# Kernel optimization log

Measured on AMD Instinct MI355X. Metric: run time of the kernel, lower is better.

Reference implementation:

```python
"""One inference step of a single-layer hybrid streaming encoder (chunk-causal, CHUNK = 64 frames).

Layer l:
  h = RMSNorm(x); z = h @ w_in   (one combined input projection, columns partitioned as
      [MLA q-latent | MLA kv-latent | MLA rotary key | GLA q | GLA k | GLA v | GLA decay low-rank |
       GLA output gate | merge gate MLA | merge gate GLA])
  branch A: multi-head latent attention (low-rank q, compressed KV latent, decoupled rotary key,
            per-head QK RMS-norm, block-causal chunk mask), output width MLA_HEADS*MLA_V = D_MODEL
  branch B: gated linear attention (per-key-dim data-dependent decay, per-token causal recurrence,
            evaluated blockwise), per-head RMS-norm and swish output gate, width GLA_HEADS*GLA_DV = D_MODEL
  x = x + (sigmoid(gate_mla) * A + sigmoid(gate_gla) * B) @ w_o
  x = x + relu(RMSNorm(x) @ w_up)^2 @ w_down

Inputs:
  x_prompt        (BATCH, SEQ, D_MODEL)          first SEQ frames of BATCH new streams, positions 0..SEQ-1
  x_sample        (DEC_BATCH, DEC_SEQ, D_MODEL)  next frames of DEC_BATCH running streams, positions PAST_LEN..
  cache_mla_ckv   (DEPTH, DEC_BATCH, PAST_LEN, MLA_KV_RANK)  normalised KV latents of the past frames
  cache_mla_krope (DEPTH, DEC_BATCH, PAST_LEN, MLA_ROPE)     rotated decoupled keys of the past frames
  state_gla       (DEPTH, DEC_BATCH, GLA_HEADS, GLA_DK, GLA_DV)  GLA recurrent state
  weights, each with a leading DEPTH axis.
Returns the tuple
  (y_prompt (BATCH, SEQ, D_MODEL), y_sample (DEC_BATCH, DEC_SEQ, D_MODEL),
   new_ckv_prompt (DEPTH, BATCH, SEQ, MLA_KV_RANK), new_krope_prompt (DEPTH, BATCH, SEQ, MLA_ROPE),
   new_state_gla_prompt (DEPTH, BATCH, GLA_HEADS, GLA_DK, GLA_DV),
   new_ckv_sample (DEPTH, DEC_BATCH, DEC_SEQ, MLA_KV_RANK), new_krope_sample (DEPTH, DEC_BATCH, DEC_SEQ, MLA_ROPE),
   new_state_gla_sample (DEPTH, DEC_BATCH, GLA_HEADS, GLA_DK, GLA_DV)).
"""
import jax, jax.numpy as jnp
from jax import lax
import numpy as np

D_MODEL = 2048
BATCH = 1
SEQ = 8192
DEPTH = 1
DEC_BATCH = 16
DEC_SEQ = 16
PAST_LEN = 2048

CHUNK = 64
EPS = 1e-6
MLA_HEADS = 16
MLA_Q_RANK = 512
MLA_KV_RANK = 512
MLA_NOPE = 128
MLA_ROPE = 64
MLA_V = 128
MLA_QK_DIM = MLA_NOPE + MLA_ROPE
MLA_SCALE = MLA_QK_DIM ** -0.5
ROPE_THETA = 10000.0
Q_BLOCK = 128
GLA_HEADS = 4
GLA_DK = 256
GLA_DV = 512
GLA_GATE_RANK = 16
GLA_TAU = 16.0
GLA_BLOCK = 16
D_FF = 4 * D_MODEL
D_IN = (MLA_Q_RANK + MLA_KV_RANK + MLA_ROPE + 2 * GLA_HEADS * GLA_DK + 2 * GLA_HEADS * GLA_DV
        + GLA_GATE_RANK + 2 * D_MODEL)


def rmsnorm(x, g):
    xf = x.astype(jnp.float32)
    inv = lax.rsqrt(jnp.mean(xf * xf, axis=-1, keepdims=True) + EPS)
    return (xf * inv * g.astype(jnp.float32)).astype(x.dtype)


def rope(x, pos):
    half = MLA_ROPE // 2
    freqs = jnp.power(ROPE_THETA, -jnp.arange(half, dtype=jnp.float32) / half)
    ang = pos[:, None] * freqs[None, :]
    shape = (ang.shape[0],) + (1,) * (x.ndim - 3) + (half,)
    cos = jnp.cos(ang).reshape(shape)
    sin = jnp.sin(ang).reshape(shape)
    xf = x.astype(jnp.float32)
    x1, x2 = xf[..., :half], xf[..., half:]
    return jnp.concatenate([x1 * cos - x2 * sin, x2 * cos + x1 * sin], axis=-1).astype(x.dtype)


def _front(x, pos, norm_g, w_in, q_norm_g, w_uq, kv_norm_g, gq_n, gq_r, gk_n, gk_r, w_a2, b_a):
    B, T, _ = x.shape
    f32 = jnp.float32
    h = rmsnorm(x, norm_g)
    z = h @ w_in
    gk_w, gv_w = GLA_HEADS * GLA_DK, GLA_HEADS * GLA_DV
    points = [int(p) for p in np.cumsum([MLA_Q_RANK, MLA_KV_RANK, MLA_ROPE, gk_w, gk_w, gv_w,
                                         GLA_GATE_RANK, gv_w, D_MODEL])]
    (q_lat, kv_lat, k_rope_raw, g_q, g_k, g_v, a_lr, out_gate, gate_mla, gate_gla) = jnp.split(z, points, axis=-1)
    q = jnp.einsum('btc,chd->bthd', rmsnorm(q_lat, q_norm_g), w_uq)
    q_nope = q[..., :MLA_NOPE].astype(f32)
    q_rope = rope(q[..., MLA_NOPE:], pos).astype(f32)
    ss = jnp.sum(q_nope * q_nope, -1, keepdims=True) + jnp.sum(q_rope * q_rope, -1, keepdims=True)
    inv_q = lax.rsqrt(ss / MLA_QK_DIM + EPS)
    qn = (q_nope * inv_q * (gq_n * gk_n).astype(f32) * MLA_SCALE).astype(x.dtype)
    qr = (q_rope * inv_q * jnp.tile((gq_r * gk_r).astype(f32), 2) * MLA_SCALE).astype(x.dtype)
    ckv = rmsnorm(kv_lat, kv_norm_g)
    krope = rope(k_rope_raw, pos)
    gla_q = g_q.reshape(B, T, GLA_HEADS, GLA_DK) * (GLA_DK ** -0.5)
    gla_k = g_k.reshape(B, T, GLA_HEADS, GLA_DK)
    gla_v = g_v.reshape(B, T, GLA_HEADS, GLA_DV)
    log_a = (jax.nn.log_sigmoid((a_lr @ w_a2 + b_a).astype(f32)) / GLA_TAU).reshape(B, T, GLA_HEADS, GLA_DK)
    return (qn, qr, ckv, krope, gla_q, gla_k, gla_v, log_a, out_gate, gate_mla, gate_gla)


def _mla_keys(ckv, krope, w_ukv):
    kv = jnp.einsum('bsc,chd->bshd', ckv, w_ukv)
    kn, v = kv[..., :MLA_NOPE], kv[..., MLA_NOPE:]
    knf = kn.astype(jnp.float32)
    krf = krope.astype(jnp.float32)
    ss = jnp.sum(knf * knf, -1) + jnp.sum(krf * krf, -1)[..., None]
    inv_k = lax.rsqrt(ss / MLA_QK_DIM + EPS)
    return kn, v, jnp.swapaxes(inv_k, 1, 2)


def _attend(qn, qr, kn, kr, v, inv_k, mask):
    s = (jnp.einsum('bqhd,bkhd->bhqk', qn, kn, preferred_element_type=jnp.float32)
         + jnp.einsum('bqhr,bkr->bhqk', qr, kr, preferred_element_type=jnp.float32))
    s = s * inv_k[:, :, None, :].astype(jnp.float32)
    if mask is not None:
        s = jnp.where(mask, s, -jnp.inf)
    p = jax.nn.softmax(s, axis=-1).astype(v.dtype)
    return jnp.einsum('bhqk,bkhd->bqhd', p, v)


def _mla_prompt_attention(qn, qr, kn, kr, v, inv_k):
    B, T, H, _ = qn.shape
    key_chunk = jnp.arange(T) // CHUNK

    def block(i):
        q0 = i * Q_BLOCK
        qn_b = lax.dynamic_slice_in_dim(qn, q0, Q_BLOCK, axis=1)
        qr_b = lax.dynamic_slice_in_dim(qr, q0, Q_BLOCK, axis=1)
        q_chunk = (q0 + jnp.arange(Q_BLOCK)) // CHUNK
        mask = key_chunk[None, :] <= q_chunk[:, None]
        return _attend(qn_b, qr_b, kn, kr, v, inv_k, mask)

    out = lax.map(block, jnp.arange(T // Q_BLOCK))
    return jnp.moveaxis(out, 0, 1).reshape(B, T, H * MLA_V)


def _gla_chunked(q, k, v, log_a, s0):
    B, T, H, DK = q.shape
    DV = v.shape[-1]
    L = GLA_BLOCK
    n = -(-T // L)
    pad = n * L - T
    f32 = jnp.float32

    def prep(a):
        a = jnp.pad(a.astype(f32), ((0, 0), (0, pad), (0, 0), (0, 0)))
        return a.reshape(B, n, L, H, a.shape[-1])

    qb, kb, vb, lab = prep(q), prep(k), prep(v), prep(log_a)
    b = jnp.cumsum(lab, axis=2)
    q_t = qb * jnp.exp(b)
    k_t = kb * jnp.exp(-b)
    b_end = b[:, :, -1]
    k_end = kb * jnp.exp(b_end[:, :, None] - b)
    tril = jnp.tril(jnp.ones((L, L), dtype=bool))
    A = jnp.where(tril, jnp.einsum('bnqhd,bnkhd->bnhqk', q_t, k_t), 0.0)
    o_intra = jnp.einsum('bnhqk,bnkhe->bnqhe', A, vb)

    def step(S, xs):
        q_n, k_n, v_n, be_n = xs
        o = jnp.einsum('blhd,bhde->blhe', q_n, S)
        S = S * jnp.exp(be_n)[..., None] + jnp.einsum('blhd,blhe->bhde', k_n, v_n)
        return S, o

    xs = (jnp.moveaxis(q_t, 1, 0), jnp.moveaxis(k_end, 1, 0), jnp.moveaxis(vb, 1, 0), jnp.moveaxis(b_end, 1, 0))
    s_fin, o_inter = lax.scan(step, s0.astype(f32), xs)
    o = o_intra + jnp.moveaxis(o_inter, 0, 1)
    return o.reshape(B, n * L, H, DV)[:, :T], s_fin


def _back(x, o_mla, o_gla, out_gate, gate_mla, gate_gla, gla_norm_g, w_o, norm_ffn_g, w_up, w_down):
    B, T, _ = x.shape
    o_gla = rmsnorm(o_gla, gla_norm_g).astype(x.dtype).reshape(B, T, GLA_HEADS * GLA_DV) * jax.nn.silu(out_gate)
    mixed = jax.nn.sigmoid(gate_mla) * o_mla + jax.nn.sigmoid(gate_gla) * o_gla
    x = x + mixed @ w_o
    h = rmsnorm(x, norm_ffn_g)
    return x + jnp.square(jax.nn.relu(h @ w_up)) @ w_down


def setup_inputs(seed: int = 0) -> dict:
    key = jax.random.key(seed)
    ks = jax.random.split(key, 22)
    f32 = jnp.float32

    def nrm(k, shape, scale=1.0):
        return jax.random.normal(k, shape, f32) * scale

    def gain(k, n):
        return 1.0 + 0.01 * jax.random.normal(k, (DEPTH, n), f32)

    return {
        "x_prompt": nrm(ks[0], (BATCH, SEQ, D_MODEL)),
        "x_sample": nrm(ks[1], (DEC_BATCH, DEC_SEQ, D_MODEL)),
        "cache_mla_ckv": nrm(ks[2], (DEPTH, DEC_BATCH, PAST_LEN, MLA_KV_RANK)),
        "cache_mla_krope": nrm(ks[3], (DEPTH, DEC_BATCH, PAST_LEN, MLA_ROPE)),
        "state_gla": nrm(ks[4], (DEPTH, DEC_BATCH, GLA_HEADS, GLA_DK, GLA_DV)),
        "norm_mix_g": gain(ks[5], D_MODEL),
        "w_in": nrm(ks[6], (DEPTH, D_MODEL, D_IN), D_MODEL ** -0.5),
        "mla_q_norm_g": gain(ks[7], MLA_Q_RANK),
        "mla_w_uq": nrm(ks[8], (DEPTH, MLA_Q_RANK, MLA_HEADS, MLA_QK_DIM), MLA_Q_RANK ** -0.5),
        "mla_kv_norm_g": gain(ks[9], MLA_KV_RANK),
        "mla_w_ukv": nrm(ks[10], (DEPTH, MLA_KV_RANK, MLA_HEADS, MLA_NOPE + MLA_V), MLA_KV_RANK ** -0.5),
        "mla_q_gain_nope": gain(ks[11], MLA_NOPE),
        "mla_q_gain_rope": gain(ks[12], MLA_ROPE // 2),
        "mla_k_gain_nope": gain(ks[13], MLA_NOPE),
        "mla_k_gain_rope": gain(ks[14], MLA_ROPE // 2),
        "gla_w_a2": nrm(ks[15], (DEPTH, GLA_GATE_RANK, GLA_HEADS * GLA_DK), GLA_GATE_RANK ** -0.5),
        "gla_b_a": nrm(ks[16], (DEPTH, GLA_HEADS * GLA_DK), 0.1),
        "gla_norm_g": gain(ks[17], GLA_DV),
        "w_o": nrm(ks[18], (DEPTH, D_MODEL, D_MODEL), D_MODEL ** -0.5),
        "norm_ffn_g": gain(ks[19], D_MODEL),
        "ffn_w_up": nrm(ks[20], (DEPTH, D_MODEL, D_FF), D_MODEL ** -0.5),
        "ffn_w_down": nrm(ks[21], (DEPTH, D_FF, D_MODEL), D_FF ** -0.5),
    }


def reference(x_prompt, x_sample, cache_mla_ckv, cache_mla_krope, state_gla,
              norm_mix_g, w_in, mla_q_norm_g, mla_w_uq, mla_kv_norm_g, mla_w_ukv,
              mla_q_gain_nope, mla_q_gain_rope, mla_k_gain_nope, mla_k_gain_rope,
              gla_w_a2, gla_b_a, gla_norm_g, w_o, norm_ffn_g, ffn_w_up, ffn_w_down):
    past_len = cache_mla_ckv.shape[2]
    pos_p = jnp.arange(x_prompt.shape[1], dtype=jnp.float32)
    pos_s = past_len + jnp.arange(x_sample.shape[1], dtype=jnp.float32)
    xp, xs = x_prompt, x_sample
    ckv_p, kr_p, st_p, ckv_s, kr_s, st_s = [], [], [], [], [], []
    for l in range(DEPTH):
        front_w = (norm_mix_g[l], w_in[l], mla_q_norm_g[l], mla_w_uq[l], mla_kv_norm_g[l],
                   mla_q_gain_nope[l], mla_q_gain_rope[l], mla_k_gain_nope[l], mla_k_gain_rope[l],
                   gla_w_a2[l], gla_b_a[l])
        back_w = (gla_norm_g[l], w_o[l], norm_ffn_g[l], ffn_w_up[l], ffn_w_down[l])

        qn, qr, ckv, kr, gq, gk, gv, la, og, gm, gg = _front(xp, pos_p, *front_w)
        kn, v, inv_k = _mla_keys(ckv, kr, mla_w_ukv[l])
        o_mla = _mla_prompt_attention(qn, qr, kn, kr, v, inv_k)
        s0 = jnp.zeros((xp.shape[0], GLA_HEADS, GLA_DK, GLA_DV), jnp.float32)
        o_gla, s_new = _gla_chunked(gq, gk, gv, la, s0)
        xp_next = _back(xp, o_mla, o_gla, og, gm, gg, *back_w)
        ckv_p.append(ckv)
        kr_p.append(kr)
        st_p.append(s_new.astype(xp.dtype))
        xp = xp_next

        qn, qr, ckv, kr, gq, gk, gv, la, og, gm, gg = _front(xs, pos_s, *front_w)
        ckv_all = jnp.concatenate([cache_mla_ckv[l], ckv], axis=1)
        kr_all = jnp.concatenate([cache_mla_krope[l], kr], axis=1)
        kn, v, inv_k = _mla_keys(ckv_all, kr_all, mla_w_ukv[l])
        o_mla = _attend(qn, qr, kn, kr_all, v, inv_k, None).reshape(xs.shape[0], xs.shape[1], MLA_HEADS * MLA_V)
        o_gla, s_new = _gla_chunked(gq, gk, gv, la, state_gla[l])
        xs_next = _back(xs, o_mla, o_gla, og, gm, gg, *back_w)
        ckv_s.append(ckv)
        kr_s.append(kr)
        st_s.append(s_new.astype(state_gla.dtype))
        xs = xs_next
    return (xp, xs, jnp.stack(ckv_p), jnp.stack(kr_p), jnp.stack(st_p),
            jnp.stack(ckv_s), jnp.stack(kr_s), jnp.stack(st_s))
```

## Files before the change

kernel.hip:

```cpp
#include <hip/hip_runtime.h>
#include <hip/hip_bf16.h>
#include <cstdio>
#include <cstdint>

#define LAS __attribute__((address_space(3)))
#define GAS __attribute__((address_space(1)))
typedef unsigned short bf16_t;
typedef short bf16x8 __attribute__((ext_vector_type(8)));
typedef short s16x4 __attribute__((ext_vector_type(4)));
typedef float f32x4 __attribute__((ext_vector_type(4)));
typedef float f32x2 __attribute__((ext_vector_type(2)));
typedef float f32x16 __attribute__((ext_vector_type(16)));
typedef unsigned u32x4 __attribute__((ext_vector_type(4)));
typedef unsigned u32x2 __attribute__((ext_vector_type(2)));

constexpr int DM = 2048, SEQ = 8192, NSAMP = 256, NTOK = 8448, NZ = 11520, DFF = 8192, DIN = 11344;
constexpr int NH = 16, QKD = 192, NOPE = 128, ROPE = 64, VD = 128, QR = 512, KVR = 512;
constexpr int GH = 4, GDK = 256, GDV = 512, GC = 256, NCH = 32;
constexpr int PAST = 2048, NKEY = 2064, NKP = 2304, DQC = 640, DECB = 16, DECS = 16;
constexpr float EPS = 1e-6f;
constexpr float LOG2E = 1.4426950408889634f;
constexpr float MLA_SCALE = 0.07216878364870322f;

constexpr size_t MiB = 1u << 20;
constexpr size_t WS_CTL = 0, CTL_BYTES = 1 * MiB;
constexpr size_t WS_FSM = 1 * MiB;
constexpr size_t WS_WSM = 7 * MiB;
constexpr size_t WS_ZL = 30 * MiB, WS_ZM = 47 * MiB, WS_ZQK = 52 * MiB, WS_ZV = 85 * MiB, WS_ZOG = 118 * MiB, WS_ZGM = 151 * MiB, WS_ZGG = 184 * MiB;
constexpr size_t WS_R1 = 217 * MiB, WS_R2 = 267 * MiB, WS_R3 = 300 * MiB, WS_R4 = 345 * MiB, WS_R5 = 381 * MiB, WS_END = 413 * MiB;
constexpr size_t F_SSQ_QL = 0, F_SSQ_KV = 8448, F_SSQ_X1 = 16896, F_KRSS = 25344, F_SSQ_QH = 33792, F_SSQ_K = F_SSQ_QH + 135168, F_SSQ_OG = F_SSQ_K + 135168,
                 F_KNSS_C = F_SSQ_OG + 33792, F_KRSS_C = F_KNSS_C + 589824, F_GAMMA = F_KRSS_C + 36864, F_ZERO_END = F_GAMMA, F_ROPE = F_GAMMA + 32768, F_END = F_ROPE + 524288;
static_assert(F_END * 4 <= 6 * MiB, "FSM");
constexpr size_t W_UQ = 0, W_UKVG = W_UQ + 3072 * 512, W_KNP = W_UKVG + 4096 * 512, W_VP = W_KNP + 2048 * 512, W_KNABS = W_VP + 2048 * 512, W_O = W_KNABS + 16 * 512 * 256, W_END = W_O + 2048 * 2048;
static_assert(W_END * 2 <= 23 * MiB, "WSM");
constexpr size_t O_Y = 0, O_CKVP = 17301504, O_KRP = 21495808, O_STP = 22020096, O_CKVS = 22544384, O_KRS = 22675456, O_STS = 22691840, O_END = 31080448;

#define RLX_AGENT __ATOMIC_RELAXED, __HIP_MEMORY_SCOPE_AGENT
__device__ __forceinline__ unsigned cvt_pk_bf16(float lo, float hi) { unsigned r; asm volatile("v_cvt_pk_bf16_f32 %0, %1, %2" : "=v"(r) : "v"(lo), "v"(hi)); return r; }
__device__ __forceinline__ float bf2f(unsigned short b) { return __uint_as_float(((unsigned)b) << 16); }
__device__ __forceinline__ float bflo(unsigned w) { return __uint_as_float(w << 16); }
__device__ __forceinline__ float bfhi(unsigned w) { return __uint_as_float(w & 0xffff0000u); }
__device__ __forceinline__ unsigned short f2bf(float f) { return (unsigned short)(cvt_pk_bf16(f, 0.f) & 0xffffu); }
__device__ __forceinline__ float sigmoidf_(float x) { return 1.f / (1.f + __expf(-x)); }
__device__ __forceinline__ float wave_sum(float v) {
#pragma unroll
    for (int o = 1; o < 64; o <<= 1) v += __shfl_xor(v, o);
    return v;
}
__device__ __forceinline__ float wave_max(float v) {
#pragma unroll
    for (int o = 1; o < 64; o <<= 1) v = fmaxf(v, __shfl_xor(v, o));
    return v;
}

#define XB_TMO      128
#define XB_XCNT(j)  (256  + 64 * (j))
#define XB_XSUB(j)  (1280 + 64 * (j))
#define XB_XGEN(j)  (2304 + 64 * (j))
#define XB_TOP      3328
#define XB_TOPGEN   3392
#define XCD_BAR_WORDS 3456
#define XB_SPIN_CAP (1u << 22)
__device__ __forceinline__ unsigned xb_ld(unsigned* p)              { return __hip_atomic_load(p, __ATOMIC_RELAXED, __HIP_MEMORY_SCOPE_AGENT); }
__device__ __forceinline__ unsigned xb_add(unsigned* p, unsigned v) { return __hip_atomic_fetch_add(p, v, __ATOMIC_RELAXED, __HIP_MEMORY_SCOPE_AGENT); }
__device__ __forceinline__ unsigned xb_xcc_id() { return (unsigned)__builtin_amdgcn_s_getreg((3 << 11) | 20) & 0xFu; }
#define XB_SPIN(cond, bar) do { unsigned _sp = 0; while (cond) { __builtin_amdgcn_s_sleep(1); \
    if ((++_sp & 255u) == 0u) { if (xb_ld(&(bar)[XB_TMO])) break; if (_sp > XB_SPIN_CAP) { atomicAdd(&(bar)[XB_TMO], 1u); break; } } } } while (0)
struct XcdBarrier { unsigned* bar; unsigned x; volatile LAS unsigned* st; };
__device__ __forceinline__ XcdBarrier xcd_barrier_post(unsigned* bar, volatile LAS unsigned* st) {
    XcdBarrier b; b.bar = bar; b.x = xb_xcc_id(); b.st = st;
    if (threadIdx.x == 0) (void)xb_add(&bar[XB_XCNT(b.x)], 1u);
    return b;
}
__device__ __forceinline__ void xcd_barrier_complete(unsigned* bar, unsigned x, unsigned& nloc, unsigned& nx) {
    const unsigned G = gridDim.x * gridDim.y * gridDim.z;
    unsigned sum, cnt, mine, sp = 0u;
    for (;;) {
        sum = 0u; cnt = 0u; mine = 0u;
#pragma unroll
        for (unsigned j = 0; j < 16; ++j) { const unsigned c = xb_ld(&bar[XB_XCNT(j)]); sum += c; cnt += (c > 0u) ? 1u : 0u; mine = (j == x) ? c : mine; }
        if (sum == G) break;
        __builtin_amdgcn_s_sleep(1);
        if ((++sp & 255u) == 0u) { if (xb_ld(&bar[XB_TMO])) break; if (sp > XB_SPIN_CAP) { atomicAdd(&bar[XB_TMO], 1u); break; } }
    }
    nloc = mine > 0u ? mine : 1u; nx = cnt > 0u ? cnt : 1u;
}
__device__ __forceinline__ void xcd_barrier(const XcdBarrier& b) {
    asm volatile("s_waitcnt vmcnt(0)" ::: "memory");
    __syncthreads();
    if (threadIdx.x == 0) {
        unsigned* bar = b.bar;
        __builtin_amdgcn_s_waitcnt(0);
        unsigned nloc = b.st[0], nx = b.st[1];
        if (nloc == 0u) { xcd_barrier_complete(bar, b.x, nloc, nx); b.st[0] = nloc; b.st[1] = nx; }
        const unsigned old = xb_add(&bar[XB_XSUB(b.x)], 1u);
        const unsigned gen = old / nloc;
        if (old + 1u == (gen + 1u) * nloc) {
            __builtin_amdgcn_fence(__ATOMIC_RELEASE, "agent");
            asm volatile("s_waitcnt vmcnt(0)" ::: "memory");
            const unsigned og = xb_add(&bar[XB_TOP], 1u);
            const unsigned tg = og / nx;
            if (og + 1u == (tg + 1u) * nx) xb_add(&bar[XB_TOPGEN], 1u);
            else XB_SPIN(xb_ld(&bar[XB_TOPGEN]) == tg, bar);
            __builtin_amdgcn_fence(__ATOMIC_ACQUIRE, "agent");
            xb_add(&bar[XB_XGEN(b.x)], 1u);
            asm volatile("s_waitcnt vmcnt(0)" ::: "memory");
        } else {
            XB_SPIN(xb_ld(&bar[XB_XGEN(b.x)]) == gen, bar);
            __builtin_amdgcn_fence(__ATOMIC_ACQUIRE, "agent");
            asm volatile("s_waitcnt vmcnt(0)" ::: "memory");
        }
    }
    __syncthreads();
}

constexpr int RING_BYTES = 131072, LDSCTL_OFF = RING_BYTES, MISC_OFF = LDSCTL_OFF + 320, LDS_BYTES = 147456;

struct Frame {
    LAS unsigned char* lds; unsigned char* ws; float* out; const float* const* in;
    int tid, lane, wave, vcu, G;
};

namespace pg8 {
constexpr int BM = 256, BK = 64, HALF = 128, HTB = HALF * BK * 2, STAGE_BYTES = 8 * HTB;
__device__ __forceinline__ int lds_byte(int r, int c) { const int st = (r >> 4) * 2 + (c >> 5), rr = r & 15, cc = c & 31, ob = rr * 64 + cc * 2; return st * 1024 + (ob ^ (((ob >> 9) & 1) << 5)); }
__device__ __forceinline__ void stage_rc(int b, int& R, int& C) { const int st = b / 1024, sb = b % 1024, swz = sb ^ (((sb >> 9) & 1) << 5); R = (st >> 1) * 16 + swz / 64; C = (st & 1) * 32 + (swz % 64) / 2; }
__device__ __forceinline__ int perm32(int rho) { const int n = rho >> 4, i = rho & 15; return 8 * (i >> 2) + 4 * n + (i & 3); }

struct GUnit { const char* A; const char* B; ptrdiff_t dA, dB; int pm, pn, aux; };
struct GCfg { unsigned lda, ldb; int nt, t1; };

typedef f32x4 Acc[2][2][4][2];

template <class Epi, class Sched>
__device__ __forceinline__ void gemm_phase(LAS unsigned char* lds, const GCfg g, const Sched& S, const Epi& E) {
    int tid_ = threadIdx.x; asm volatile("" : "+v"(tid_));
    const int tid = tid_, wid = __builtin_amdgcn_readfirstlane(tid >> 6), lane = tid & 63, wr = wid >> 2, wc = wid & 3, fr = lane & 15, fq = lane >> 4;
    const int nt = g.nt, t1 = g.t1;
    unsigned voffA[2], voffB[2];
#pragma unroll
    for (int i = 0; i < 2; ++i) { int R, C; stage_rc(tid * 16 + i * 8192, R, C); const int Rb = (R & ~31) + perm32(R & 31);
        voffA[i] = (unsigned)R * g.lda + (unsigned)C * 2u; voffB[i] = (unsigned)Rb * g.ldb + (unsigned)C * 2u; }
    const size_t kstep = (size_t)(BK * 2);
    const size_t hstepA = (size_t)HALF * g.lda, hstepB = (size_t)HALF * g.ldb;
    const unsigned ldsw = (unsigned)wid * 1024u;
    const int aoff = lds_byte(wr * 64 + fr, fq * 8), boff = lds_byte(wc * 32 + fr, fq * 8);
#define PG8_SA(b, h) (((b) * 2 + (h)) * HTB)
#define PG8_SB(b, h) ((4 + (b) * 2 + (h)) * HTB)
#define PG8_STAGE(bufoff, gbase, voff) do { _Pragma("unroll") for (int _i = 0; _i < 2; ++_i) \
        __builtin_amdgcn_global_load_lds((const unsigned*)((const char*)(gbase) + (voff)[_i]), (LAS unsigned*)(lds + (bufoff) + ldsw + _i * 8192), 16, 0, 0); } while (0)
#define PG8_LDA(dst, b, h) do { _Pragma("unroll") for (int m = 0; m < 4; ++m) _Pragma("unroll") for (int k = 0; k < 2; ++k) dst[m][k] = *(const LAS bf16x8*)(lds + PG8_SA(b, h) + aoff + m * 2048 + k * 1024); } while (0)
#define PG8_LDB(dst, b, h) do { _Pragma("unroll") for (int n = 0; n < 2; ++n) _Pragma("unroll") for (int k = 0; k < 2; ++k) dst[n][k] = *(const LAS bf16x8*)(lds + PG8_SB(b, h) + boff + n * 2048 + k * 1024); } while (0)
#define PG8_MMA(ai, bj, At, Bt) do { __builtin_amdgcn_s_setprio(1); _Pragma("unroll") for (int m = 0; m < 4; ++m) _Pragma("unroll") for (int n = 0; n < 2; ++n) _Pragma("unroll") for (int k = 0; k < 2; ++k) \
        acc[ai][bj][m][n] = __builtin_amdgcn_mfma_f32_16x16x32_bf16(Bt[n][k], At[m][k], acc[ai][bj][m][n], 0, 0, 0); __builtin_amdgcn_s_setprio(0); } while (0)
#define PG8_WAIT_V(n) asm volatile("s_waitcnt vmcnt(" #n ")" ::: "memory")
#define PG8_WAIT_L(n) asm volatile("s_waitcnt lgkmcnt(" #n ")" ::: "memory")
#define PG8_BAR __builtin_amdgcn_s_barrier()
#define PG8_SCHED __builtin_amdgcn_sched_barrier(0)
#define PG8_APTR(u, t) ((u).A + (ptrdiff_t)(t) * (ptrdiff_t)kstep + (((t) >= t1) ? (u).dA : (ptrdiff_t)0))
#define PG8_BPTR(u, t) ((u).B + (ptrdiff_t)(t) * (ptrdiff_t)kstep + (((t) >= t1) ? (u).dB : (ptrdiff_t)0))
    GUnit cur, nxt; int ui = 0;
    if (!S.next(0, cur)) return;
    Acc acc;
#pragma unroll
    for (int a = 0; a < 2; ++a)
#pragma unroll
        for (int b = 0; b < 2; ++b)
#pragma unroll
            for (int m = 0; m < 4; ++m)
#pragma unroll
                for (int n = 0; n < 2; ++n) acc[a][b][m][n] = (f32x4){0.f, 0.f, 0.f, 0.f};
    bf16x8 At[4][2], B0[2][2], B1[2][2];
    {
        const char* cA = cur.A; const char* cB = cur.B;
        PG8_STAGE(PG8_SB(0, 0), cB, voffB); PG8_STAGE(PG8_SB(0, 1), cB + hstepB, voffB); PG8_STAGE(PG8_SA(0, 0), cA, voffA); PG8_STAGE(PG8_SA(0, 1), cA + hstepA, voffA);
        if (wr == 1) PG8_BAR;
        PG8_WAIT_V(2); PG8_BAR;
        PG8_STAGE(PG8_SB(1, 0), cB + kstep, voffB); PG8_STAGE(PG8_SA(1, 0), cA + kstep, voffA); PG8_STAGE(PG8_SB(1, 1), cB + hstepB + kstep, voffB);
        PG8_WAIT_V(6); PG8_BAR;
    }
    for (;;) {
        const bool has_next = S.next(ui + 1, nxt);
        if (!has_next) nxt = cur;
        for (int t = 0; t < nt; t += 2) {
            const bool last = (t == nt - 2);
            const char* a1 = PG8_APTR(cur, t + 1);
            const char* a2 = last ? nxt.A : PG8_APTR(cur, t + 2); const char* b2 = last ? nxt.B : PG8_BPTR(cur, t + 2);
            const char* a3 = last ? nxt.A + kstep : PG8_APTR(cur, t + 3); const char* b3 = last ? nxt.B + kstep : PG8_BPTR(cur, t + 3);
            PG8_LDB(B0, 0, 0); PG8_LDB(B1, 0, 1); PG8_SCHED; PG8_LDA(At, 0, 0); PG8_STAGE(PG8_SA(1, 1), a1 + hstepA, voffA);
            PG8_WAIT_V(8); PG8_WAIT_L(0); PG8_BAR; PG8_MMA(0, 0, At, B0); PG8_MMA(0, 1, At, B1); PG8_BAR; PG8_SCHED;
            PG8_LDA(At, 0, 1); PG8_STAGE(PG8_SB(0, 0), b2, voffB); PG8_STAGE(PG8_SB(0, 1), b2 + hstepB, voffB); PG8_STAGE(PG8_SA(0, 0), a2, voffA);
            PG8_WAIT_V(8); PG8_WAIT_L(0); PG8_BAR; PG8_MMA(1, 0, At, B0); PG8_MMA(1, 1, At, B1); PG8_BAR; PG8_SCHED;
            PG8_LDB(B0, 1, 0); PG8_LDB(B1, 1, 1); PG8_SCHED; PG8_LDA(At, 1, 0); PG8_STAGE(PG8_SA(0, 1), a2 + hstepA, voffA);
            PG8_WAIT_V(8); PG8_WAIT_L(0); PG8_BAR; PG8_MMA(0, 0, At, B0); PG8_MMA(0, 1, At, B1); PG8_BAR; PG8_SCHED;
            PG8_LDA(At, 1, 1); PG8_STAGE(PG8_SB(1, 0), b3, voffB); PG8_STAGE(PG8_SB(1, 1), b3 + hstepB, voffB); PG8_STAGE(PG8_SA(1, 0), a3, voffA);
            PG8_WAIT_V(8); PG8_WAIT_L(0); PG8_BAR; PG8_MMA(1, 0, At, B0); PG8_MMA(1, 1, At, B1); PG8_BAR; PG8_SCHED;
        }
        if (wr == 0) PG8_BAR;
        { int fr_ = fr, fq_ = fq; asm volatile("" : "+v"(fr_), "+v"(fq_));
          E(acc, cur, wr, wc, fr_, fq_); }
        if (!has_next) break;
#pragma unroll
        for (int a = 0; a < 2; ++a)
#pragma unroll
            for (int b = 0; b < 2; ++b)
#pragma unroll
                for (int m = 0; m < 4; ++m)
#pragma unroll
                    for (int n = 0; n < 2; ++n) acc[a][b][m][n] = (f32x4){0.f, 0.f, 0.f, 0.f};
        cur = nxt; ++ui;
        if (wr == 1) PG8_BAR;
    }
    PG8_WAIT_V(0);
    PG8_BAR;
#undef PG8_SA
#undef PG8_SB
#undef PG8_STAGE
#undef PG8_LDA
#undef PG8_LDB
#undef PG8_MMA
#undef PG8_WAIT_V
#undef PG8_WAIT_L
#undef PG8_BAR
#undef PG8_SCHED
#undef PG8_APTR
#undef PG8_BPTR
}

__device__ __forceinline__ void tile_of(int L, int nM, int nN, int& pm, int& pn) {
    const int nig = 8 * nN, gid = L / nig, fm = gid * 8, gsz = (nM - fm) < 8 ? (nM - fm) : 8, r = L % nig;
    pm = fm + r % gsz; pn = r / gsz;
}
}

enum { M_INPROJ = 0, M_QUP, M_KVUP, M_CNORM, M_QABS, M_S, M_PC, M_O, M_GLA_A, M_GLA_DS, M_GLA_O, M_WO, M_UP, M_DOWN };

struct EP { unsigned char* ws; float* out; const float* xp; const float* xs; };

__device__ __forceinline__ u32x4 pack8(const f32x4 v0, const f32x4 v1) {
    u32x4 w; w.x = cvt_pk_bf16(v0[0], v0[1]); w.y = cvt_pk_bf16(v0[2], v0[3]); w.z = cvt_pk_bf16(v1[0], v1[1]); w.w = cvt_pk_bf16(v1[2], v1[3]); return w;
}
__device__ __forceinline__ float sumsq8(const f32x4 a, const f32x4 b) {
    return (a[0] * a[0] + a[1] * a[1]) + (a[2] * a[2] + a[3] * a[3]) + (b[0] * b[0] + b[1] * b[1]) + (b[2] * b[2] + b[3] * b[3]);
}
__device__ __forceinline__ float red_fq(float s) { s += __shfl_xor(s, 16); s += __shfl_xor(s, 32); return s; }

template <int MODE> struct Epi {
    EP p;
    __device__ __forceinline__ void operator()(const pg8::Acc& acc, const pg8::GUnit& u, int wr, int wc, int fr, int fq) const {
        unsigned char* ws = p.ws;
        float* fsm = (float*)(ws + WS_FSM);
        const int rt0 = wr * 64 + fr;
        const int ct0 = wc * 32 + 8 * fq;
        if constexpr (MODE == M_INPROJ) {
            const int pn = u.pn; bf16_t* base; int ld;
            if (pn < 4) { base = (bf16_t*)(ws + WS_ZL) + pn * 256; ld = 1024; }
            else if (pn < 12) { base = (bf16_t*)(ws + WS_ZQK) + (pn - 4) * 256; ld = 2048; }
            else if (pn < 20) { base = (bf16_t*)(ws + WS_ZV) + (pn - 12) * 256; ld = 2048; }
            else if (pn < 28) { base = (bf16_t*)(ws + WS_ZOG) + (pn - 20) * 256; ld = 2048; }
            else if (pn < 36) { base = (bf16_t*)(ws + WS_ZGM) + (pn - 28) * 256; ld = 2048; }
            else if (pn < 44) { base = (bf16_t*)(ws + WS_ZGG) + (pn - 36) * 256; ld = 2048; }
            else { base = (bf16_t*)(ws + WS_ZM); ld = 256; }
            float* ssq = fsm + (pn < 2 ? F_SSQ_QL : F_SSQ_KV);
#pragma unroll
            for (int ai = 0; ai < 2; ++ai)
#pragma unroll
                for (int m = 0; m < 4; ++m) {
                    const int row = u.pm * 256 + rt0 + ai * 128 + m * 16;
                    bf16_t* rowp = base + (size_t)row * ld + ct0;
                    *(u32x4*)(rowp) = pack8(acc[ai][0][m][0], acc[ai][0][m][1]);
                    *(u32x4*)(rowp + 128) = pack8(acc[ai][1][m][0], acc[ai][1][m][1]);
                    if (pn < 4) {
                        float s = sumsq8(acc[ai][0][m][0], acc[ai][0][m][1]) + sumsq8(acc[ai][1][m][0], acc[ai][1][m][1]);
                        s = red_fq(s);
                        if (fq == 0) atomicAdd(ssq + row, s);
                    }
                }
        } else if constexpr (MODE == M_QUP) {
            bf16_t* Qp = (bf16_t*)(ws + WS_R1);
            float* ssq = fsm + F_SSQ_QH;
#pragma unroll
            for (int bj = 0; bj < 2; ++bj) {
                const int c = u.pn * 256 + bj * 128 + ct0, h = c / 192, j = c - h * 192;
                const int hw = (u.pn * 256 + bj * 128 + wc * 32) / 192;
#pragma unroll
                for (int ai = 0; ai < 2; ++ai)
#pragma unroll
                    for (int m = 0; m < 4; ++m) {
                        const int row = u.pm * 256 + rt0 + ai * 128 + m * 16;
                        *(u32x4*)(Qp + ((size_t)h * NTOK + row) * 192 + j) = pack8(acc[ai][bj][m][0], acc[ai][bj][m][1]);
                        float s = red_fq(sumsq8(acc[ai][bj][m][0], acc[ai][bj][m][1]));
                        if (fq == 0) atomicAdd(ssq + (size_t)row * 16 + hw, s);
                    }
            }
        } else if constexpr (MODE == M_KVUP) {
            bf16_t* Kp = (bf16_t*)(p.out + O_Y); bf16_t* Vp = (bf16_t*)(ws + WS_R2);
            const float* ssq_kv = fsm + F_SSQ_KV; float* ssq_k = fsm + F_SSQ_K;
            const int h = u.pn;
#pragma unroll
            for (int ai = 0; ai < 2; ++ai)
#pragma unroll
                for (int m = 0; m < 4; ++m) {
                    const int row = u.pm * 256 + rt0 + ai * 128 + m * 16;
                    const float inv = rsqrtf(ssq_kv[row] * (1.f / 512.f) + EPS);
                    const f32x4 k0 = acc[ai][0][m][0] * inv, k1 = acc[ai][0][m][1] * inv, v0 = acc[ai][1][m][0] * inv, v1 = acc[ai][1][m][1] * inv;
                    if (row < SEQ) {
                        *(u32x4*)(Kp + ((size_t)h * SEQ + row) * 192 + ct0) = pack8(k0, k1);
                        *(u32x4*)(Vp + ((size_t)h * SEQ + row) * 128 + ct0) = pack8(v0, v1);
                    }
                    float s = red_fq(sumsq8(k0, k1));
                    if (fq == 0) atomicAdd(ssq_k + (size_t)row * 16 + h, s);
                }
        } else if constexpr (MODE == M_CNORM) {
            float* knss = fsm + F_KNSS_C;
#pragma unroll
            for (int bj = 0; bj < 2; ++bj)
#pragma unroll
                for (int ai = 0; ai < 2; ++ai)
#pragma unroll
                    for (int m = 0; m < 4; ++m) {
                        const int row = u.pm * 256 + rt0 + ai * 128 + m * 16;
                        float s = red_fq(sumsq8(acc[ai][bj][m][0], acc[ai][bj][m][1]));
                        if (fq == 0) atomicAdd(knss + (size_t)row * 16 + u.pn * 2 + bj, s);
                    }
        } else if constexpr (MODE == M_QABS) {
            bf16_t* Qcat = (bf16_t*)(p.out + O_Y) + 48 * MiB / 2;
            const int h = u.aux;
#pragma unroll
            for (int ai = 0; ai < 2; ++ai)
#pragma unroll
                for (int m = 0; m < 4; ++m) {
                    const int r = rt0 + ai * 128 + m * 16, b = r >> 4, q = r & 15;
                    bf16_t* rowp = Qcat + ((size_t)b * 256 + h * 16 + q) * DQC + u.pn * 256 + ct0;
                    *(u32x4*)(rowp) = pack8(acc[ai][0][m][0], acc[ai][0][m][1]);
                    *(u32x4*)(rowp + 128) = pack8(acc[ai][1][m][0], acc[ai][1][m][1]);
                }
        } else if constexpr (MODE == M_S) {
            float* Sb = p.out + O_Y;
            const float* knss = fsm + F_KNSS_C; const float* krss = fsm + F_KRSS_C;
            const int b = u.aux;
#pragma unroll
            for (int ai = 0; ai < 2; ++ai)
#pragma unroll
                for (int m = 0; m < 4; ++m) {
                    const int r = rt0 + ai * 128 + m * 16, h = r >> 4;
#pragma unroll
                    for (int bj = 0; bj < 2; ++bj) {
                        const int k = u.pn * 256 + bj * 128 + ct0;
                        const size_t kr = (size_t)b * NKP + k;
                        f32x4 o0, o1;
#pragma unroll
                        for (int i = 0; i < 4; ++i) {
                            o0[i] = acc[ai][bj][m][0][i] * rsqrtf((knss[(kr + i) * 16 + h] + krss[kr + i]) * (1.f / 192.f) + EPS);
                            o1[i] = acc[ai][bj][m][1][i] * rsqrtf((knss[(kr + 4 + i) * 16 + h] + krss[kr + 4 + i]) * (1.f / 192.f) + EPS);
                        }
                        float* dst = Sb + ((size_t)b * 256 + r) * NKP + k;
                        *(f32x4*)dst = o0; *(f32x4*)(dst + 4) = o1;
                        asm volatile("" ::: "memory");
                    }
                }
        } else if constexpr (MODE == M_PC) {
            float* PCp = (float*)(ws + WS_R1);
            const int b = u.aux >> 2, ks = u.aux & 3;
#pragma unroll
            for (int ai = 0; ai < 2; ++ai)
#pragma unroll
                for (int m = 0; m < 4; ++m) {
                    const int r = rt0 + ai * 128 + m * 16, h = r >> 4, q = r & 15;
                    float* rowp = PCp + (((size_t)ks * 16 + h) * 256 + b * 16 + q) * 512 + u.pn * 256 + ct0;
#pragma unroll
                    for (int bj = 0; bj < 2; ++bj) { *(f32x4*)(rowp + bj * 128) = acc[ai][bj][m][0]; *(f32x4*)(rowp + bj * 128 + 4) = acc[ai][bj][m][1]; }
                }
        } else if constexpr (MODE == M_O) {
            bf16_t* Zgm = (bf16_t*)(ws + WS_ZGM);
            const int h = u.aux, bj = h & 1;
#pragma unroll
            for (int ai = 0; ai < 2; ++ai)
#pragma unroll
                for (int m = 0; m < 4; ++m) {
                    const int r = rt0 + ai * 128 + m * 16;
                    bf16_t* gp = Zgm + (size_t)(SEQ + r) * 2048 + h * 128 + ct0;
                    const u32x4 g = *(const u32x4*)gp;
                    const f32x4 a0 = bj ? acc[ai][1][m][0] : acc[ai][0][m][0], a1 = bj ? acc[ai][1][m][1] : acc[ai][0][m][1];
                    f32x4 o0, o1;
                    o0[0] = a0[0] * sigmoidf_(bflo(g.x)); o0[1] = a0[1] * sigmoidf_(bfhi(g.x)); o0[2] = a0[2] * sigmoidf_(bflo(g.y)); o0[3] = a0[3] * sigmoidf_(bfhi(g.y));
                    o1[0] = a1[0] * sigmoidf_(bflo(g.z)); o1[1] = a1[1] * sigmoidf_(bfhi(g.z)); o1[2] = a1[2] * sigmoidf_(bflo(g.w)); o1[3] = a1[3] * sigmoidf_(bfhi(g.w));
                    *(u32x4*)gp = pack8(o0, o1);
                }
        } else if constexpr (MODE == M_GLA_A) {
            bf16_t* Am = (bf16_t*)(ws + WS_ZQK) + (size_t)u.aux * 65536;
#pragma unroll
            for (int ai = 0; ai < 2; ++ai)
#pragma unroll
                for (int m = 0; m < 4; ++m) {
                    const int t = rt0 + ai * 128 + m * 16;
#pragma unroll
                    for (int bj = 0; bj < 2; ++bj) {
                        const int s0 = bj * 128 + ct0;
                        f32x4 a0 = acc[ai][bj][m][0], a1 = acc[ai][bj][m][1];
#pragma unroll
                        for (int i = 0; i < 4; ++i) { if (s0 + i > t) a0[i] = 0.f; if (s0 + 4 + i > t) a1[i] = 0.f; }
                        *(u32x4*)(Am + (size_t)t * 256 + s0) = pack8(a0, a1);
                        asm volatile("" ::: "memory");
                    }
                }
        } else if constexpr (MODE == M_GLA_DS) {
            bf16_t* dS = (bf16_t*)(ws + WS_R1) + (size_t)u.aux * 131072;
#pragma unroll
            for (int ai = 0; ai < 2; ++ai)
#pragma unroll
                for (int m = 0; m < 4; ++m) {
                    const int e = u.pm * 256 + rt0 + ai * 128 + m * 16;
                    bf16_t* rowp = dS + (size_t)e * 256 + ct0;
                    *(u32x4*)(rowp) = pack8(acc[ai][0][m][0], acc[ai][0][m][1]);
                    *(u32x4*)(rowp + 128) = pack8(acc[ai][1][m][0], acc[ai][1][m][1]);
                }
        } else if constexpr (MODE == M_GLA_O) {
            bf16_t* Zv = (bf16_t*)(ws + WS_ZV); float* ssq = fsm + F_SSQ_OG;
            const int h = u.aux >> 5, c = u.aux & 31;
#pragma unroll
            for (int ai = 0; ai < 2; ++ai)
#pragma unroll
                for (int m = 0; m < 4; ++m) {
                    const int t = c * 256 + rt0 + ai * 128 + m * 16;
                    bf16_t* rowp = Zv + (size_t)t * 2048 + h * 512 + u.pn * 256 + ct0;
                    *(u32x4*)(rowp) = pack8(acc[ai][0][m][0], acc[ai][0][m][1]);
                    *(u32x4*)(rowp + 128) = pack8(acc[ai][1][m][0], acc[ai][1][m][1]);
                    float s = red_fq(sumsq8(acc[ai][0][m][0], acc[ai][0][m][1]) + sumsq8(acc[ai][1][m][0], acc[ai][1][m][1]));
                    if (fq == 0) atomicAdd(ssq + (size_t)t * 4 + h, s);
                }
        } else if constexpr (MODE == M_WO) {
            float* Y = p.out + O_Y; bf16_t* x1b = (bf16_t*)(ws + WS_R2); float* ssq = fsm + F_SSQ_X1;
#pragma unroll
            for (int ai = 0; ai < 2; ++ai)
#pragma unroll
                for (int m = 0; m < 4; ++m) {
                    const int row = u.pm * 256 + rt0 + ai * 128 + m * 16;
                    const float* xr = (row < SEQ ? p.xp + (size_t)row * DM : p.xs + (size_t)(row - SEQ) * DM) + u.pn * 256 + ct0;
                    float s = 0.f;
#pragma unroll
                    for (int bj = 0; bj < 2; ++bj) {
                        const f32x4 x0 = *(const f32x4*)(xr + bj * 128) + acc[ai][bj][m][0], x1 = *(const f32x4*)(xr + bj * 128 + 4) + acc[ai][bj][m][1];
                        float* yp = Y + (size_t)row * DM + u.pn * 256 + bj * 128 + ct0;
                        *(f32x4*)yp = x0; *(f32x4*)(yp + 4) = x1;
                        *(u32x4*)(x1b + (size_t)row * DM + u.pn * 256 + bj * 128 + ct0) = pack8(x0, x1);
                        s += sumsq8(x0, x1);
                    }
                    s = red_fq(s);
                    if (fq == 0) atomicAdd(ssq + row, s);
                }
        } else if constexpr (MODE == M_UP) {
            bf16_t* Hb = (bf16_t*)(ws + WS_ZL); const float* ssq = fsm + F_SSQ_X1;
#pragma unroll
            for (int ai = 0; ai < 2; ++ai)
#pragma unroll
                for (int m = 0; m < 4; ++m) {
                    const int row = u.pm * 256 + rt0 + ai * 128 + m * 16;
                    const float inv2 = 1.f / (ssq[row] * (1.f / 2048.f) + EPS);
#pragma unroll
                    for (int bj = 0; bj < 2; ++bj) {
                        f32x4 a0 = acc[ai][bj][m][0], a1 = acc[ai][bj][m][1];
#pragma unroll
                        for (int i = 0; i < 4; ++i) { const float r0 = fmaxf(a0[i], 0.f), r1 = fmaxf(a1[i], 0.f); a0[i] = r0 * r0 * inv2; a1[i] = r1 * r1 * inv2; }
                        *(u32x4*)(Hb + (size_t)row * DFF + u.pn * 256 + bj * 128 + ct0) = pack8(a0, a1);
                    }
                }
        } else if constexpr (MODE == M_DOWN) {
            float* Y = p.out + O_Y;
#pragma unroll
            for (int ai = 0; ai < 2; ++ai)
#pragma unroll
                for (int m = 0; m < 4; ++m) {
                    const int row = u.pm * 256 + rt0 + ai * 128 + m * 16;
#pragma unroll
                    for (int bj = 0; bj < 2; ++bj) {
                        float* yp = Y + (size_t)row * DM + u.pn * 256 + bj * 128 + ct0;
                        const f32x4 y0 = *(const f32x4*)yp + acc[ai][bj][m][0], y1 = *(const f32x4*)(yp + 4) + acc[ai][bj][m][1];
                        *(f32x4*)yp = y0; *(f32x4*)(yp + 4) = y1;
                    }
                }
        }
    }
};

template <int MODE> struct Sched {
    unsigned char* ws; float* out; int G, c, n;
    __device__ __forceinline__ bool next(int i, pg8::GUnit& u) const {
        const int L = i * G + c; if (L >= n) return false;
        u.dA = 0; u.dB = 0; u.aux = 0;
        if constexpr (MODE == M_INPROJ) {
            pg8::tile_of(L, 33, 45, u.pm, u.pn);
            u.A = (const char*)(ws + WS_R2) + (size_t)u.pm * 256 * 4096; u.B = (const char*)(ws + WS_R1) + (size_t)u.pn * 256 * 4096;
        } else if constexpr (MODE == M_QUP) {
            pg8::tile_of(L, 33, 12, u.pm, u.pn);
            u.A = (const char*)(ws + WS_ZL) + (size_t)u.pm * 256 * 2048; u.B = (const char*)(ws + WS_WSM) + (W_UQ + (size_t)u.pn * 256 * 512) * 2;
        } else if constexpr (MODE == M_KVUP) {
            pg8::tile_of(L, 33, 16, u.pm, u.pn);
            u.A = (const char*)(ws + WS_ZL) + (size_t)u.pm * 256 * 2048 + 1024; u.B = (const char*)(ws + WS_WSM) + (W_UKVG + (size_t)u.pn * 256 * 512) * 2;
        } else if constexpr (MODE == M_CNORM) {
            pg8::tile_of(L, 144, 8, u.pm, u.pn);
            u.A = (const char*)(ws + WS_R3) + (size_t)u.pm * 256 * (DQC * 2); u.B = (const char*)(ws + WS_WSM) + (W_KNP + (size_t)u.pn * 256 * 512) * 2;
        } else if constexpr (MODE == M_QABS) {
            const int h = L >> 1; u.pm = 0; u.pn = L & 1; u.aux = h;
            u.A = (const char*)(out + O_Y) + 53 * MiB + (size_t)h * 256 * 512; u.B = (const char*)(ws + WS_WSM) + (W_KNABS + ((size_t)h * 512 + u.pn * 256) * 256) * 2;
        } else if constexpr (MODE == M_S) {
            const int b = L / 9; u.pm = 0; u.pn = L - b * 9; u.aux = b;
            u.A = (const char*)(out + O_Y) + 48 * MiB + (size_t)b * 256 * (DQC * 2); u.B = (const char*)(ws + WS_R3) + ((size_t)b * NKP + u.pn * 256) * (DQC * 2);
        } else if constexpr (MODE == M_PC) {
            const int b = L / 6, r = L - b * 6, ks = r >> 1; u.pm = 0; u.pn = r & 1; u.aux = b * 4 + ks;
            u.A = (const char*)(ws + WS_R5) + ((size_t)b * 256 * NKP + ks * 768) * 2; u.B = (const char*)(ws + WS_R4) + (((size_t)b * 512 + u.pn * 256) * NKP + ks * 768) * 2;
        } else if constexpr (MODE == M_O) {
            const int h = L; u.pm = 0; u.pn = 0; u.aux = h;
            u.A = (const char*)(ws + WS_ZQK) + 16 * MiB + (size_t)h * 256 * 1024; u.B = (const char*)(ws + WS_WSM) + (W_VP + (size_t)(h & ~1) * 128 * 512) * 2;
        } else if constexpr (MODE == M_GLA_A) {
            u.pm = 0; u.pn = 0; u.aux = L;
            u.A = (const char*)(ws + WS_ZL) + (size_t)L * 131072; u.B = (const char*)(ws + WS_R5) + (size_t)L * 131072;
        } else if constexpr (MODE == M_GLA_DS) {
            const int hc = L >> 1; u.pm = L & 1; u.pn = 0; u.aux = hc;
            u.A = (const char*)(out + O_STS) + ((size_t)hc * 512 + u.pm * 256) * 512; u.B = (const char*)(ws + WS_R5) + 16 * MiB + (size_t)hc * 131072;
        } else if constexpr (MODE == M_GLA_O) {
            const int hc = L >> 1; u.pm = 0; u.pn = L & 1; u.aux = hc;
            u.A = (const char*)(ws + WS_ZQK) + (size_t)hc * 131072; u.B = (const char*)(out + O_STS) + ((size_t)hc * 512 + u.pn * 256) * 512;
            { const char* A2 = (const char*)(ws + WS_ZL) + (size_t)hc * 131072; const char* B2 = (const char*)(ws + WS_R2) + ((size_t)hc * 512 + u.pn * 256) * 512;
              u.dA = (A2 - 4 * 128) - u.A; u.dB = (B2 - 4 * 128) - u.B; }
        } else if constexpr (MODE == M_WO) {
            pg8::tile_of(L, 33, 8, u.pm, u.pn);
            u.A = (const char*)(ws + WS_ZOG) + (size_t)u.pm * 256 * 4096; u.B = (const char*)(ws + WS_WSM) + (W_O + (size_t)u.pn * 256 * 2048) * 2;
        } else if constexpr (MODE == M_UP) {
            pg8::tile_of(L, 33, 32, u.pm, u.pn);
            u.A = (const char*)(ws + WS_R2) + (size_t)u.pm * 256 * 4096; u.B = (const char*)(ws + WS_R1) + (size_t)u.pn * 256 * 4096;
        } else if constexpr (MODE == M_DOWN) {
            pg8::tile_of(L, 33, 8, u.pm, u.pn);
            u.A = (const char*)(ws + WS_ZL) + (size_t)u.pm * 256 * 16384; u.B = (const char*)(ws + WS_R3) + (size_t)u.pn * 256 * 16384;
        }
        return true;
    }
};

template <int MODE>
__device__ __forceinline__ void run_gemm(Frame& F, const EP& ep, int n_units, unsigned lda, unsigned ldb, int nt, int t1, int& rot) {
    Sched<MODE> S; S.ws = F.ws; S.out = F.out; S.G = F.G; S.c = (F.vcu + F.G - rot) % F.G; S.n = n_units;
    Epi<MODE> E; E.p = ep;
    pg8::GCfg g; g.lda = lda; g.ldb = ldb; g.nt = nt; g.t1 = t1;
    pg8::gemm_phase<Epi<MODE>, Sched<MODE>>(F.lds, g, S, E);
    rot = (rot + n_units) % F.G;
}

namespace att {
constexpr int NW = 8, QBLK = 32, KVBLK = 64, QB = 256;
constexpr int SHM_V = KVBLK * 128 * 2, SHM_K = KVBLK * 192 * 2;
constexpr int LDS_ATT = 2 * SHM_V + 2 * SHM_K + NW * 64 * 4;
constexpr float THR = 8.f;
#define KSWZ(row, colB) ((row) * 384 + ((colB) ^ ((((row) >> 1) & 7) << 4)))
#define SBAR() __builtin_amdgcn_sched_barrier(0)
__device__ __forceinline__ int v_st(int k, int c) { const int kk = (k & ~0xC) | ((k & 4) << 1) | ((k & 8) >> 1); return ((kk >> 3) * 4 + (c >> 5)) * 512 + ((kk & 7) * 32 + (c & 31)) * 2; }
__device__ __forceinline__ int v_rd_base(int lane) { return ((lane & 3) << 3) | (((lane >> 2) & 3) << 6) | (((lane >> 4) & 1) << 5) | (((lane >> 5) & 1) << 8); }
constexpr int v_rd_off(int d0, int ks, int half) { return d0 * 512 + ks * 4096 + half * 2048; }
__device__ __forceinline__ int crow(int r, int hi) { return (r & 3) + 8 * (r >> 2) + 4 * hi; }
__device__ __forceinline__ unsigned cvtpk(float lo, float hi) { unsigned r; asm volatile("v_cvt_pk_bf16_f32 %0, %1, %2" : "=v"(r) : "v"(lo), "v"(hi)); return r; }

__device__ __forceinline__ void partialSM(f32x16& p0, f32x16& p1, float& m_reg, float& mn, float& alpha) {
    float pmax = p0[0];
#pragma unroll
    for (int r = 1; r < 16; ++r) pmax = fmaxf(pmax, p0[r]);
#pragma unroll
    for (int r = 0; r < 16; ++r) pmax = fmaxf(pmax, p1[r]);
    { auto rr = __builtin_amdgcn_permlane32_swap(__float_as_uint(pmax), __float_as_uint(pmax), false, false);
      pmax = fmaxf(__uint_as_float(rr[0]), __uint_as_float(rr[1])); }
    if (__builtin_expect(__all((pmax - m_reg) <= THR), 1)) { mn = m_reg; alpha = 1.f; }
    else { mn = fmaxf(m_reg, pmax); alpha = __builtin_amdgcn_exp2f(m_reg - mn); m_reg = mn; }
#pragma unroll
    for (int r = 0; r < 16; ++r) p0[r] = p0[r] - mn;
#pragma unroll
    for (int r = 0; r < 16; ++r) p1[r] = p1[r] - mn;
#pragma unroll
    for (int r = 0; r < 16; ++r) p0[r] = __builtin_amdgcn_exp2f(p0[r]);
}
__device__ __forceinline__ void finishSM(f32x16& p0, f32x16& p1, float alpha, float& l_reg, bf16x8& pa0, bf16x8& pa1, bf16x8& pa2, bf16x8& pa3) {
#pragma unroll
    for (int r = 0; r < 16; ++r) p1[r] = __builtin_amdgcn_exp2f(p1[r]);
    float ps = 0;
#pragma unroll
    for (int r = 0; r < 16; ++r) ps += p0[r];
#pragma unroll
    for (int r = 0; r < 16; ++r) ps += p1[r];
    { auto rr = __builtin_amdgcn_permlane32_swap(__float_as_uint(ps), __float_as_uint(ps), false, false);
      ps = __uint_as_float(rr[0]) + __uint_as_float(rr[1]); }
    l_reg = l_reg * alpha + ps;
#define PK4(P, B_, OUT) do { unsigned a0 = cvtpk(P[B_+0], P[B_+1]), a1 = cvtpk(P[B_+2], P[B_+3]);                          \
        unsigned b0 = cvtpk(P[B_+4], P[B_+5]), b1 = cvtpk(P[B_+6], P[B_+7]);                                             \
        auto r0 = __builtin_amdgcn_permlane32_swap(a0, b0, false, false); auto r1 = __builtin_amdgcn_permlane32_swap(a1, b1, false, false); \
        u32x4 w = {r0[0], r1[0], r0[1], r1[1]}; OUT = *reinterpret_cast<bf16x8*>(&w); } while (0)
    PK4(p0, 0, pa0); PK4(p0, 8, pa1); PK4(p1, 0, pa2); PK4(p1, 8, pa3);
#undef PK4
}
template <int KB>
__device__ __forceinline__ void qkt(f32x16& p0, f32x16& p1, const char* K_lds, int r32, int hi, const bf16x8* qr) {
    p0 = f32x16{}; p1 = f32x16{};
    const char* kb[4];
#pragma unroll
    for (int dd = 0; dd < 4; ++dd) kb[dd] = K_lds + KB * SHM_K + KSWZ(r32, (dd * 16 + hi * 8) * 2);
#pragma unroll
    for (int d0 = 0; d0 < 12; ++d0) { const char* a = kb[d0 & 3] + (d0 >> 2) * 128;
        bf16x8 b0 = *reinterpret_cast<const bf16x8*>(a);
        bf16x8 b1 = *reinterpret_cast<const bf16x8*>(a + 32 * 384);
        p0 = __builtin_amdgcn_mfma_f32_32x32x16_bf16(b0, qr[d0], p0, 0, 0, 0);
        p1 = __builtin_amdgcn_mfma_f32_32x32x16_bf16(b1, qr[d0], p1, 0, 0, 0); }
}
template <int VB>
__device__ __forceinline__ void pv_tile(f32x16* o, int vb0, bf16x8 pa0, bf16x8 pa1, bf16x8 pa2, bf16x8 pa3) {
#define TRRD(dst, off) asm volatile("ds_read_b64_tr_b16 %0, %1 offset:%2" : "=&v"(dst) : "v"(vb0), "i"(off) : "memory")
#define PV_D0(d0) do { s16x4 l0, l1, l2, l3, h0, h1, h2, h3; constexpr int b_ = VB * SHM_V + v_rd_off(d0, 0, 0); \
        TRRD(l0, b_); TRRD(h0, b_ + 2048); TRRD(l1, b_ + 4096); TRRD(h1, b_ + 6144); TRRD(l2, b_ + 8192); TRRD(h2, b_ + 10240); TRRD(l3, b_ + 12288); TRRD(h3, b_ + 14336); \
        asm volatile("s_waitcnt lgkmcnt(0)" ::: "memory"); SBAR();   \
        o[d0] = __builtin_amdgcn_mfma_f32_32x32x16_bf16(pa0, (bf16x8){l0[0], l0[1], l0[2], l0[3], h0[0], h0[1], h0[2], h0[3]}, o[d0], 0, 0, 0);   \
        o[d0] = __builtin_amdgcn_mfma_f32_32x32x16_bf16(pa1, (bf16x8){l1[0], l1[1], l1[2], l1[3], h1[0], h1[1], h1[2], h1[3]}, o[d0], 0, 0, 0);   \
        o[d0] = __builtin_amdgcn_mfma_f32_32x32x16_bf16(pa2, (bf16x8){l2[0], l2[1], l2[2], l2[3], h2[0], h2[1], h2[2], h2[3]}, o[d0], 0, 0, 0);   \
        o[d0] = __builtin_amdgcn_mfma_f32_32x32x16_bf16(pa3, (bf16x8){l3[0], l3[1], l3[2], l3[3], h3[0], h3[1], h3[2], h3[3]}, o[d0], 0, 0, 0); } while (0)
    PV_D0(0); PV_D0(1); PV_D0(2); PV_D0(3);
#undef PV_D0
#undef TRRD
}

struct BlockRef { const bf16_t* Q; const bf16_t* K; const bf16_t* V; bf16_t* G; int qb; };
struct Seam { bf16x8 qr[12]; bf16x8 st_v0, st_v1, st_k0, st_k1, st_k2; };

#define VMW() asm volatile("s_waitcnt vmcnt(0)" ::: "memory")
#define VMWN(n) asm volatile("s_waitcnt vmcnt(%0)" :: "i"(n) : "memory")
#define LD8(p) (*reinterpret_cast<const bf16x8*>(p))
#define SLOAD_H(Kp, Vp, k0) do { S.st_v0 = LD8((Vp) + (size_t)((k0) + sr) * 128 + sc); S.st_v1 = LD8((Vp) + (size_t)((k0) + 32 + sr) * 128 + sc); \
        const bf16_t* kt_ = (Kp) + (size_t)(k0) * 192 + tid * 8; S.st_k0 = LD8(kt_); S.st_k1 = LD8(kt_ + 4096); S.st_k2 = LD8(kt_ + 8192); } while (0)
#define SWRITE_HK(bf) do { *(bf16x8*)(K_lds + (bf) * SHM_K + kw0) = S.st_k0; *(bf16x8*)(K_lds + (bf) * SHM_K + kw1) = S.st_k1; *(bf16x8*)(K_lds + (bf) * SHM_K + kw2) = S.st_k2; } while (0)
#define SWRITE_HV(bf) do { *(bf16x8*)(V_lds + (bf) * SHM_V + vst0) = S.st_v0; *(bf16x8*)(V_lds + (bf) * SHM_V + vst1) = S.st_v1; } while (0)
#define SWRITE_H(bf) do { SWRITE_HV(bf); SWRITE_HK(bf); } while (0)
#define KW_OFFS() const int g0_ = tid, g1_ = tid + 512, g2_ = tid + 1024; \
    const int kw0 = KSWZ(g0_ / 24, (g0_ % 24) * 16), kw1 = KSWZ(g1_ / 24, (g1_ % 24) * 16), kw2 = KSWZ(g2_ / 24, (g2_ % 24) * 16)

__device__ __forceinline__ void prime(const BlockRef& cur, char* lds, Seam& S) {
    int tid_ = threadIdx.x; asm volatile("" : "+v"(tid_));
    const int tid = tid_;
    const int sr = tid >> 4, sc = (tid & 15) * 8; char* K_lds = lds + 2 * SHM_V;
    KW_OFFS();
    SLOAD_H(cur.K, cur.V, 0); VMW(); SWRITE_HK(0);
    __syncthreads();
}
__device__ __forceinline__ void block(const BlockRef& cur, const BlockRef& nxt, char* lds, Seam& S) {
    int tid_ = threadIdx.x; asm volatile("" : "+v"(tid_));
    const int tid = tid_, wid = __builtin_amdgcn_readfirstlane(tid >> 6), lane = tid & 63, r32 = lane & 31, hi = lane >> 5;
    const int NT = 4 * cur.qb + 4;
    const int tmax = 4 * cur.qb + (wid >> 1);
    char* V_lds = lds; char* K_lds = lds + 2 * SHM_V;
    float* wsf = (float*)(lds + 2 * SHM_V + 2 * SHM_K) + wid * 64; float* li_l = wsf, * al_l = wsf + 32;
    float m_reg = -1e30f, l_reg = 0; f32x16 o[4] = {};
    const int sr = tid >> 4, sc = (tid & 15) * 8, vst0 = v_st(sr, sc), vst1 = v_st(32 + sr, sc);
    KW_OFFS();
    const int vb0 = (int)(uintptr_t)V_lds + v_rd_base(lane);
    const bf16_t* Kh = cur.K; const bf16_t* Vh = cur.V;
#define RESC(a) do { if (__any((a) < 1.f)) { if (hi == 0) al_l[r32] = (a); asm volatile("s_waitcnt lgkmcnt(0)" ::: "memory");              \
                     _Pragma("unroll") for (int d_ = 0; d_ < 4; ++d_) _Pragma("unroll") for (int r = 0; r < 16; ++r) o[d_][r] *= al_l[crow(r, hi)]; } } while (0)
#define KBASE(t) ((t) * KVBLK)
#define MASKT(P0_, P1_, t) do { if ((t) > tmax) { const float NEG_ = -__builtin_inff(); _Pragma("unroll") for (int r = 0; r < 16; ++r) { P0_[r] = NEG_; P1_[r] = NEG_; } } } while (0)
    constexpr int NQL = 0;
#define SEAM_K0() do { VMWN(NQL); SWRITE_HK(0); SBAR(); } while (0)
    f32x16 pA0, pA1, pB0, pB1; float mnA, mnB, alA, alB; bf16x8 pa0, pa1, pa2, pa3;
#pragma unroll
    for (int d0 = 0; d0 < 12; ++d0) S.qr[d0] = LD8(cur.Q + (size_t)(wid * QBLK + r32) * 192 + d0 * 16 + hi * 8);
    SWRITE_HV(0); SBAR();
    SLOAD_H(Kh, Vh, KBASE(1));
    SBAR(); qkt<0>(pA0, pA1, K_lds, r32, hi, S.qr);
    MASKT(pA0, pA1, 0); partialSM(pA0, pA1, m_reg, mnA, alA);
    VMW(); SWRITE_H(1);
    __syncthreads();
#define HALF_STEP(PX0, PX1, mnX, alX, PY0, PY1, alY, t, KB, VB, SB) do {                                                      \
        SBAR(); qkt<KB>(PX0, PX1, K_lds, r32, hi, S.qr);                                                          \
        finishSM(PY0, PY1, alY, l_reg, pa0, pa1, pa2, pa3); SBAR();                                                           \
        if ((t) + 1 < NT) { SLOAD_H(Kh, Vh, KBASE((t) + 1)); SBAR(); }                                               \
        pv_tile<VB>(o, vb0, pa0, pa1, pa2, pa3); MASKT(PX0, PX1, (t)); partialSM(PX0, PX1, m_reg, mnX, alX);                                        \
        __syncthreads();                                                                                                      \
        if ((t) + 1 < NT) { VMW(); SWRITE_H(SB); }                                                                          \
        RESC(alX); __syncthreads(); } while (0)
    for (int t = 1; t + 1 < NT; t += 2) {
        HALF_STEP(pB0, pB1, mnB, alB, pA0, pA1, alA, t, 1, 0, 0);
        HALF_STEP(pA0, pA1, mnA, alA, pB0, pB1, alB, t + 1, 0, 1, 1);
    }
    SBAR(); qkt<1>(pB0, pB1, K_lds, r32, hi, S.qr); SBAR();
    SLOAD_H(nxt.K, nxt.V, 0); SBAR();
    finishSM(pA0, pA1, alA, l_reg, pa0, pa1, pa2, pa3); SBAR();
    pv_tile<0>(o, vb0, pa0, pa1, pa2, pa3);
    MASKT(pB0, pB1, NT - 1); partialSM(pB0, pB1, m_reg, mnB, alB); __syncthreads(); RESC(alB);
    finishSM(pB0, pB1, alB, l_reg, pa0, pa1, pa2, pa3); SBAR(); pv_tile<1>(o, vb0, pa0, pa1, pa2, pa3);
    SBAR(); SEAM_K0();
    if (hi == 0) li_l[r32] = l_reg; asm volatile("s_waitcnt lgkmcnt(0)" ::: "memory");
    float rli[16];
#pragma unroll
    for (int r = 0; r < 16; ++r) rli[r] = __builtin_amdgcn_rcpf(li_l[crow(r, hi)]);
    bf16_t* Gw = cur.G + (size_t)(wid * QBLK) * 2048;
#pragma unroll
    for (int r = 0; r < 16; ++r) { const int orow = crow(r, hi);
#pragma unroll
        for (int d0 = 0; d0 < 4; ++d0) {
            bf16_t* gp = Gw + (size_t)orow * 2048 + d0 * 32 + r32;
            const float gate = bf2f(*gp);
            const float v = o[d0][r] * rli[r] * sigmoidf_(gate);
            const float vn = __shfl_xor(v, 1);
            if ((r32 & 1) == 0) *(unsigned*)gp = cvtpk(v, vn); } }
    __syncthreads();
#undef RESC
#undef KBASE
#undef MASKT
#undef SEAM_K0
#undef HALF_STEP
}
#undef VMW
#undef VMWN
#undef LD8
#undef SLOAD_H
#undef SWRITE_HK
#undef SWRITE_HV
#undef SWRITE_H
#undef KW_OFFS
#undef KSWZ
#undef SBAR
}

#define LDS_WAIT() asm volatile("s_waitcnt lgkmcnt(0)" ::: "memory")
__device__ __forceinline__ unsigned pk2(float lo, float hi) { return cvt_pk_bf16(lo, hi); }

__device__ __forceinline__ void tr_item(const float* src, size_t ldn, bf16_t* dst, size_t ldk, int k0, int ndst0, int srcn, const float* kscale, LAS float* scr, int lane) {
#pragma unroll 8
    for (int i = 0; i < 32; ++i) { const int kk = 2 * i + (lane >> 5);
        float v = 0.f; if (srcn >= 0) { v = src[(size_t)(k0 + kk) * ldn + srcn]; if (kscale) v *= kscale[k0 + kk]; }
        scr[kk * 33 + (lane & 31)] = v; }
    LDS_WAIT(); asm volatile("" ::: "memory");
    const int c = lane & 7;
#pragma unroll
    for (int j = 0; j < 4; ++j) { const int n = (lane >> 3) + 8 * j; const LAS float* s = scr + (8 * c) * 33 + n;
        u32x4 o; o.x = pk2(s[0 * 33], s[1 * 33]); o.y = pk2(s[2 * 33], s[3 * 33]); o.z = pk2(s[4 * 33], s[5 * 33]); o.w = pk2(s[6 * 33], s[7 * 33]);
        *(u32x4*)(dst + (size_t)(ndst0 + n) * ldk + k0 + 8 * c) = o; }
    LDS_WAIT(); asm volatile("" ::: "memory");
}
__device__ __forceinline__ int win_src(int n) {
    if (n < 1024) return n;
    if (n < 5120) return n + 64;
    if (n < 11264) return n + 80;
    const int lc = n - 11264;
    if (lc < 64) return 1024 + lc;
    if (lc < 80) return 5184 + (lc - 64);
    return -1;
}

__device__ __forceinline__ void p0_prologue(Frame& F) {
    LAS float* scr = (LAS float*)(F.lds + F.wave * 16384);
    const int gw = F.vcu * 8 + F.wave, NGW = F.G * 8, lane = F.lane;
    const int gt = gw * 64 + lane, NGT = NGW * 64;
    unsigned char* ws = F.ws; bf16_t* wsm = (bf16_t*)(ws + WS_WSM); float* fsm = (float*)(ws + WS_FSM);
    for (int i = gt; i < (int)F_ZERO_END; i += NGT) fsm[i] = 0.f;
    {
        const float* g = F.in[5]; bf16_t* hb = (bf16_t*)(ws + WS_R2);
        for (int row = gw; row < NTOK; row += NGW) {
            const float* xr = row < SEQ ? F.in[0] + (size_t)row * DM : F.in[1] + (size_t)(row - SEQ) * DM;
            f32x4 v[8]; float s = 0.f;
#pragma unroll
            for (int j = 0; j < 8; ++j) { v[j] = *(const f32x4*)(xr + (lane + 64 * j) * 4); s += (v[j][0] * v[j][0] + v[j][1] * v[j][1]) + (v[j][2] * v[j][2] + v[j][3] * v[j][3]); }
            const float inv = rsqrtf(wave_sum(s) * (1.f / DM) + EPS);
#pragma unroll
            for (int j = 0; j < 8; ++j) { const f32x4 gg = *(const f32x4*)(g + (lane + 64 * j) * 4);
                u32x2 o; o.x = pk2(v[j][0] * inv * gg[0], v[j][1] * inv * gg[1]); o.y = pk2(v[j][2] * inv * gg[2], v[j][3] * inv * gg[3]);
                *(u32x2*)(hb + (size_t)row * DM + (lane + 64 * j) * 4) = o; }
        }
    }
    {
        const float* wukv = F.in[10]; bf16_t* wk = wsm + W_KNABS;
        for (int i = gt; i < 16 * 512 * 32; i += NGT) { const int j8 = (i & 31) * 8, c = (i >> 5) & 511, h = i >> 14;
            u32x4 o = {0u, 0u, 0u, 0u};
            if (j8 < 128) { const float* s = wukv + (size_t)c * 4096 + h * 256 + j8; const f32x4 a = *(const f32x4*)s, b = *(const f32x4*)(s + 4);
                o.x = pk2(a[0], a[1]); o.y = pk2(a[2], a[3]); o.z = pk2(b[0], b[1]); o.w = pk2(b[2], b[3]); }
            *(u32x4*)(wk + ((size_t)h * 512 + c) * 256 + j8) = o; }
    }
    constexpr int I_IN = 32 * 360, I_UQ = 8 * 96, I_UKV = 8 * 128, I_KN = 8 * 64, I_V = 8 * 64, I_O = 32 * 64;
    constexpr int NIT = I_IN + I_UQ + I_UKV + I_KN + I_V + I_O;
    for (int it = gw; it < NIT; it += NGW) {
        int r = it; const int n = lane & 31;
        if (r < I_IN) { const int kb = r / 360, nb = r % 360; tr_item(F.in[6], DIN, (bf16_t*)(ws + WS_R1), 2048, kb * 64, nb * 32, win_src(nb * 32 + n), nullptr, scr, lane); continue; } r -= I_IN;
        if (r < I_UQ) { const int kb = r / 96, nb = r % 96; tr_item(F.in[8], 3072, wsm + W_UQ, 512, kb * 64, nb * 32, nb * 32 + n, F.in[7], scr, lane); continue; } r -= I_UQ;
        if (r < I_UKV) { const int kb = r / 128, nb = r % 128; tr_item(F.in[10], 4096, wsm + W_UKVG, 512, kb * 64, nb * 32, nb * 32 + n, F.in[9], scr, lane); continue; } r -= I_UKV;
        if (r < I_KN) { const int kb = r / 64, nb = r % 64; const int nd = nb * 32 + n; tr_item(F.in[10], 4096, wsm + W_KNP, 512, kb * 64, nb * 32, (nd >> 7) * 256 + (nd & 127), nullptr, scr, lane); continue; } r -= I_KN;
        if (r < I_V) { const int kb = r / 64, nb = r % 64; const int nd = nb * 32 + n; tr_item(F.in[10], 4096, wsm + W_VP, 512, kb * 64, nb * 32, (nd >> 7) * 256 + 128 + (nd & 127), nullptr, scr, lane); continue; } r -= I_V;
        { const int kb = r / 64, nb = r % 64; tr_item(F.in[18], 2048, wsm + W_O, 2048, kb * 64, nb * 32, nb * 32 + n, nullptr, scr, lane); }
    }
}

__device__ __forceinline__ void p2_ckv_krope(Frame& F) {
    const int gw = F.vcu * 8 + F.wave, NGW = F.G * 8, lane = F.lane;
    unsigned char* ws = F.ws; float* fsm = (float*)(ws + WS_FSM);
    const bf16_t* ZL = (const bf16_t*)(ws + WS_ZL); const bf16_t* ZM = (const bf16_t*)(ws + WS_ZM);
    const float* gkv = F.in[9]; const float* cs = fsm + F_ROPE;
    for (int t = gw; t < NTOK; t += NGW) {
        const float inv = rsqrtf(fsm[F_SSQ_KV + t] * (1.f / 512.f) + EPS);
        const u32x4 w = *(const u32x4*)(ZL + (size_t)t * 1024 + 512 + lane * 8);
        const f32x4 g0 = *(const f32x4*)(gkv + lane * 8), g1 = *(const f32x4*)(gkv + lane * 8 + 4);
        f32x4 o0, o1;
        o0[0] = bflo(w.x) * inv * g0[0]; o0[1] = bfhi(w.x) * inv * g0[1]; o0[2] = bflo(w.y) * inv * g0[2]; o0[3] = bfhi(w.y) * inv * g0[3];
        o1[0] = bflo(w.z) * inv * g1[0]; o1[1] = bfhi(w.z) * inv * g1[1]; o1[2] = bflo(w.w) * inv * g1[2]; o1[3] = bfhi(w.w) * inv * g1[3];
        float* oc = t < SEQ ? F.out + O_CKVP + (size_t)t * 512 : F.out + O_CKVS + (size_t)(t - SEQ) * 512;
        *(f32x4*)(oc + lane * 8) = o0; *(f32x4*)(oc + lane * 8 + 4) = o1;
        float ss = 0.f;
        if (lane < 32) {
            const float x1 = bf2f(ZM[(size_t)t * 256 + lane]), x2 = bf2f(ZM[(size_t)t * 256 + 32 + lane]);
            const int pos = t < SEQ ? t : PAST + ((t - SEQ) & 15);
            const float c = cs[pos * 64 + lane], s = cs[pos * 64 + 32 + lane];
            const float y1 = x1 * c - x2 * s, y2 = x2 * c + x1 * s;
            float* ok = t < SEQ ? F.out + O_KRP + (size_t)t * 64 : F.out + O_KRS + (size_t)(t - SEQ) * 64;
            ok[lane] = y1; ok[32 + lane] = y2; ss = y1 * y1 + y2 * y2;
        }
        ss = wave_sum(ss);
        if (lane == 0) fsm[F_KRSS + t] = ss;
    }
}

__device__ __forceinline__ void p3_finalize_qk(Frame& F) {
    const int gw = F.vcu * 8 + F.wave, NGW = F.G * 8, lane = F.lane, l = lane & 31;
    unsigned char* ws = F.ws; float* fsm = (float*)(ws + WS_FSM); const float* cs = fsm + F_ROPE;
    bf16_t* Qp = (bf16_t*)(ws + WS_R1); bf16_t* Kp = (bf16_t*)(F.out + O_Y);
    bf16_t* Qcat = (bf16_t*)(F.out + O_Y) + 48 * MiB / 2; bf16_t* QnA = (bf16_t*)(F.out + O_Y) + 53 * MiB / 2;
    const float* gqn = F.in[11]; const float* gqr = F.in[12]; const float* gkn = F.in[13]; const float* gkr = F.in[14];
    for (int p = gw * 2 + (lane >> 5); p < NTOK * 16; p += NGW * 2) {
        const int t = p >> 4, h = p & 15;
        const float al = rsqrtf(fsm[F_SSQ_QL + t] * (1.f / 512.f) + EPS);
        const float invq = rsqrtf(al * al * fsm[F_SSQ_QH + p] * (1.f / 192.f) + EPS);
        const float sc = al * invq * MLA_SCALE * LOG2E;
        bf16_t* q = Qp + ((size_t)h * NTOK + t) * 192;
        const int r = t - SEQ, b = r >> 4, qi = r & 15;
        if (l < 16) {
            const u32x4 w = *(const u32x4*)(q + l * 8);
            const f32x4 a0 = *(const f32x4*)(gqn + l * 8), a1 = *(const f32x4*)(gqn + l * 8 + 4), b0 = *(const f32x4*)(gkn + l * 8), b1 = *(const f32x4*)(gkn + l * 8 + 4);
            u32x4 o;
            o.x = pk2(bflo(w.x) * sc * a0[0] * b0[0], bfhi(w.x) * sc * a0[1] * b0[1]); o.y = pk2(bflo(w.y) * sc * a0[2] * b0[2], bfhi(w.y) * sc * a0[3] * b0[3]);
            o.z = pk2(bflo(w.z) * sc * a1[0] * b1[0], bfhi(w.z) * sc * a1[1] * b1[1]); o.w = pk2(bflo(w.w) * sc * a1[2] * b1[2], bfhi(w.w) * sc * a1[3] * b1[3]);
            *(u32x4*)(q + l * 8) = o;
            if (t >= SEQ) { bf16_t* qa = QnA + ((size_t)h * 256 + r) * 256; *(u32x4*)(qa + l * 8) = o; *(u32x4*)(qa + 128 + l * 8) = (u32x4){0u, 0u, 0u, 0u}; }
        } else if (l < 20) {
            const int k = l - 16; const int pos = t < SEQ ? t : PAST + qi;
            const u32x4 w1 = *(const u32x4*)(q + 128 + 8 * k), w2 = *(const u32x4*)(q + 160 + 8 * k);
            float x1[8] = {bflo(w1.x), bfhi(w1.x), bflo(w1.y), bfhi(w1.y), bflo(w1.z), bfhi(w1.z), bflo(w1.w), bfhi(w1.w)};
            float x2[8] = {bflo(w2.x), bfhi(w2.x), bflo(w2.y), bfhi(w2.y), bflo(w2.z), bfhi(w2.z), bflo(w2.w), bfhi(w2.w)};
            float y1[8], y2[8];
#pragma unroll
            for (int i = 0; i < 8; ++i) { const int ii = 8 * k + i; const float c = cs[pos * 64 + ii], s = cs[pos * 64 + 32 + ii], g = gqr[ii] * gkr[ii] * sc;
                y1[i] = (x1[i] * c - x2[i] * s) * g; y2[i] = (x2[i] * c + x1[i] * s) * g; }
            u32x4 o1 = {pk2(y1[0], y1[1]), pk2(y1[2], y1[3]), pk2(y1[4], y1[5]), pk2(y1[6], y1[7])};
            u32x4 o2 = {pk2(y2[0], y2[1]), pk2(y2[2], y2[3]), pk2(y2[4], y2[5]), pk2(y2[6], y2[7])};
            *(u32x4*)(q + 128 + 8 * k) = o1; *(u32x4*)(q + 160 + 8 * k) = o2;
            if (t >= SEQ) { bf16_t* qc = Qcat + ((size_t)b * 256 + h * 16 + qi) * DQC; *(u32x4*)(qc + 512 + 8 * k) = o1; *(u32x4*)(qc + 544 + 8 * k) = o2; }
        } else if (l < 28) {
            if (t >= SEQ) { bf16_t* qc = Qcat + ((size_t)b * 256 + h * 16 + qi) * DQC; *(u32x4*)(qc + 576 + 8 * (l - 20)) = (u32x4){0u, 0u, 0u, 0u}; }
        }
    }
    for (int p = gw * 2 + (lane >> 5); p < SEQ * 16; p += NGW * 2) {
        const int t = p >> 4, h = p & 15;
        const float invk = rsqrtf((fsm[F_SSQ_K + p] + fsm[F_KRSS + t]) * (1.f / 192.f) + EPS);
        bf16_t* k = Kp + ((size_t)h * SEQ + t) * 192;
        if (l < 16) {
            const u32x4 w = *(const u32x4*)(k + l * 8); u32x4 o;
            o.x = pk2(bflo(w.x) * invk, bfhi(w.x) * invk); o.y = pk2(bflo(w.y) * invk, bfhi(w.y) * invk); o.z = pk2(bflo(w.z) * invk, bfhi(w.z) * invk); o.w = pk2(bflo(w.w) * invk, bfhi(w.w) * invk);
            *(u32x4*)(k + l * 8) = o;
        } else if (l < 24) {
            const float* kr = F.out + O_KRP + (size_t)t * 64 + (l - 16) * 8; const f32x4 a = *(const f32x4*)kr, b = *(const f32x4*)(kr + 4);
            u32x4 o = {pk2(a[0] * invk, a[1] * invk), pk2(a[2] * invk, a[3] * invk), pk2(b[0] * invk, b[1] * invk), pk2(b[2] * invk, b[3] * invk)};
            *(u32x4*)(k + 128 + (l - 16) * 8) = o;
        }
    }
}
__device__ __forceinline__ void p3_kcat_ct(Frame& F) {
    LAS float* scr = (LAS float*)(F.lds + F.wave * 16384);
    const int gw = F.vcu * 8 + F.wave, NGW = F.G * 8, lane = F.lane;
    const int gt = gw * 64 + lane, NGT = NGW * 64;
    unsigned char* ws = F.ws; float* fsm = (float*)(ws + WS_FSM);
    bf16_t* Kcat = (bf16_t*)(ws + WS_R3); bf16_t* CT = (bf16_t*)(ws + WS_R4);
    const float* cckv = F.in[2]; const float* ckr = F.in[3];
    for (int row = gw; row < DECB * NKP; row += NGW) {
        const int b = row / NKP, k = row - b * NKP;
        bf16_t* dst = Kcat + (size_t)row * DQC;
        float ss = 0.f;
#pragma unroll
        for (int j = 0; j < 2; ++j) { const int ch = lane + 64 * j; if (ch >= 80) break;
            u32x4 o = {0u, 0u, 0u, 0u};
            if (k < NKEY && ch < 72) {
                const float* s;
                if (ch < 64) s = (k < PAST ? cckv + ((size_t)b * PAST + k) * 512 : F.out + O_CKVS + (size_t)(b * 16 + k - PAST) * 512) + ch * 8;
                else s = (k < PAST ? ckr + ((size_t)b * PAST + k) * 64 : F.out + O_KRS + (size_t)(b * 16 + k - PAST) * 64) + (ch - 64) * 8;
                const f32x4 a = *(const f32x4*)s, c = *(const f32x4*)(s + 4);
                o.x = pk2(a[0], a[1]); o.y = pk2(a[2], a[3]); o.z = pk2(c[0], c[1]); o.w = pk2(c[2], c[3]);
                if (ch >= 64) ss = (a[0] * a[0] + a[1] * a[1]) + (a[2] * a[2] + a[3] * a[3]) + (c[0] * c[0] + c[1] * c[1]) + (c[2] * c[2] + c[3] * c[3]);
            }
            *(u32x4*)(dst + ch * 8) = o; }
        ss = wave_sum(ss);
        if (lane == 0) fsm[F_KRSS_C + row] = ss;
    }
    for (int it = gw; it < 16 * 32 * 16; it += NGW) {
        const int b = it >> 9, r = it & 511, kb = r >> 4, nb = r & 15;
        tr_item(cckv + (size_t)b * PAST * 512, 512, CT + (size_t)b * 512 * NKP, NKP, kb * 64, nb * 32, nb * 32 + (lane & 31), nullptr, scr, lane);
    }
    for (int i = gt; i < 16 * 512 * 32; i += NGT) { const int ch = i & 31, c = (i >> 5) & 511, b = i >> 14;
        u32x4 o = {0u, 0u, 0u, 0u};
        if (ch < 2) { const float* s = F.out + O_CKVS + (size_t)(b * 16 + ch * 8) * 512 + c;
            o.x = pk2(s[0], s[512]); o.y = pk2(s[1024], s[1536]); o.z = pk2(s[2048], s[2560]); o.w = pk2(s[3072], s[3584]); }
        *(u32x4*)(CT + ((size_t)b * 512 + c) * NKP + PAST + ch * 8) = o; }
}
__device__ __forceinline__ float logsig16(float x) { return (fminf(x, 0.f) - log1pf(__expf(-fabsf(x)))) * (1.f / 16.f); }
__device__ __forceinline__ void p3_gla_prep(Frame& F) {
    unsigned char* ws = F.ws; float* fsm = (float*)(ws + WS_FSM);
    const bf16_t* ZQK = (const bf16_t*)(ws + WS_ZQK); const bf16_t* ZV = (const bf16_t*)(ws + WS_ZV); const bf16_t* ZM = (const bf16_t*)(ws + WS_ZM);
    bf16_t* qt = (bf16_t*)(ws + WS_ZL); bf16_t* kt = (bf16_t*)(ws + WS_R5); bf16_t* kendT = (bf16_t*)(ws + WS_R5) + 8 * MiB; bf16_t* vT = (bf16_t*)(F.out + O_STS);
    const float* wa2 = F.in[15]; const float* ba_ = F.in[16];
    LAS float* alr_s = (LAS float*)F.lds;
    LAS float* tot_s = (LAS float*)(F.lds + 16384);
    LAS unsigned char* tile = F.lds + 16384 + 2048;
    const int tid = F.tid;
    for (int un = F.vcu; un < 256; un += F.G) {
        const int hc = un >> 1, dh = un & 1, h = hc >> 5, c = hc & 31;
        const int dl = tid & 127, qtr = tid >> 7, d = dh * 128 + dl;
        { const int tt = tid >> 1, half = tid & 1; const u32x4 w = *(const u32x4*)(ZM + (size_t)(c * 256 + tt) * 256 + 64 + half * 8);
          LAS float* a = alr_s + tt * 16 + half * 8;
          a[0] = bflo(w.x); a[1] = bfhi(w.x); a[2] = bflo(w.y); a[3] = bfhi(w.y); a[4] = bflo(w.z); a[5] = bfhi(w.z); a[6] = bflo(w.w); a[7] = bfhi(w.w); }
        float wa[16];
#pragma unroll
        for (int r = 0; r < 16; ++r) wa[r] = wa2[r * 1024 + h * 256 + d];
        const float ba = ba_[h * 256 + d];
        __syncthreads();
        float tot = 0.f;
        for (int i = 0; i < 64; ++i) { const LAS float* a = alr_s + (qtr * 64 + i) * 16; float x = ba;
#pragma unroll
            for (int r = 0; r < 16; ++r) x += a[r] * wa[r];
            tot += logsig16(x); }
        tot_s[qtr * 128 + dl] = tot;
        __syncthreads();
        float off = 0.f, bend = 0.f;
#pragma unroll
        for (int q = 0; q < 4; ++q) { const float v = tot_s[q * 128 + dl]; bend += v; if (q < qtr) off += v; }
        if (qtr == 0) fsm[F_GAMMA + hc * 256 + d] = __expf(bend);
        float bcum = off;
        for (int i = 0; i < 64; ++i) { const int tl = qtr * 64 + i; const LAS float* a = alr_s + tl * 16; float x = ba;
#pragma unroll
            for (int r = 0; r < 16; ++r) x += a[r] * wa[r];
            bcum += logsig16(x);
            const size_t trow = (size_t)(c * 256 + tl) * 2048;
            const float gq = bf2f(ZQK[trow + h * 256 + d]), gk = bf2f(ZQK[trow + 1024 + h * 256 + d]);
            qt[(size_t)hc * 65536 + tl * 256 + d] = f2bf(gq * 0.0625f * __expf(bcum));
            kt[(size_t)hc * 65536 + tl * 256 + d] = f2bf(gk * __expf(-bcum));
            *(LAS bf16_t*)(tile + dl * 520 + tl * 2) = f2bf(gk * __expf(bend - bcum)); }
        __syncthreads();
#pragma unroll 4
        for (int j = 0; j < 16; ++j) { const int g = tid + 512 * j, row = g >> 6, ch = g & 63;
            const u32x2 v = *(const LAS u32x2*)(tile + row * 520 + ch * 8);
            *(u32x2*)(kendT + (size_t)hc * 65536 + (size_t)(dh * 128 + row) * 256 + ch * 4) = v; }
        __syncthreads();
    }
    LAS unsigned char* tl2 = F.lds;
    for (int it = F.vcu; it < 1024; it += F.G) {
        const int hc = it >> 3, eb = it & 7, h = hc >> 5, c = hc & 31, e0 = eb * 64;
#pragma unroll
        for (int j = 0; j < 4; ++j) { const int g = tid + 512 * j, t = g >> 3, ch = g & 7;
            const u32x4 w = *(const u32x4*)(ZV + (size_t)(c * 256 + t) * 2048 + h * 512 + e0 + ch * 8);
            LAS unsigned char* p = tl2 + (ch * 8) * 520 + t * 2;
            *(LAS bf16_t*)(p) = (bf16_t)(w.x & 0xffff); *(LAS bf16_t*)(p + 520) = (bf16_t)(w.x >> 16);
            *(LAS bf16_t*)(p + 2 * 520) = (bf16_t)(w.y & 0xffff); *(LAS bf16_t*)(p + 3 * 520) = (bf16_t)(w.y >> 16);
            *(LAS bf16_t*)(p + 4 * 520) = (bf16_t)(w.z & 0xffff); *(LAS bf16_t*)(p + 5 * 520) = (bf16_t)(w.z >> 16);
            *(LAS bf16_t*)(p + 6 * 520) = (bf16_t)(w.w & 0xffff); *(LAS bf16_t*)(p + 7 * 520) = (bf16_t)(w.w >> 16); }
        __syncthreads();
#pragma unroll
        for (int j = 0; j < 8; ++j) { const int g = tid + 512 * j, row = g >> 6, ch = g & 63;
            const u32x2 v = *(const LAS u32x2*)(tl2 + row * 520 + ch * 8);
            *(u32x2*)(vT + ((size_t)hc * 512 + e0 + row) * 256 + ch * 4) = v; }
        __syncthreads();
    }
}

__device__ __forceinline__ void p6_softmax_scan(Frame& F) {
    const int gw = F.vcu * 8 + F.wave, NGW = F.G * 8, lane = F.lane;
    unsigned char* ws = F.ws; float* fsm = (float*)(ws + WS_FSM);
    const float* Sb = F.out + O_Y; bf16_t* P = (bf16_t*)(ws + WS_R5);
    for (int R = gw; R < 16 * 256; R += NGW) {
        const float* sr = Sb + (size_t)R * NKP; f32x4 v[9]; float m = -3.0e38f;
#pragma unroll
        for (int j = 0; j < 9; ++j) { const int k = (lane + 64 * j) * 4; v[j] = *(const f32x4*)(sr + k);
#pragma unroll
            for (int i = 0; i < 4; ++i) { if (k + i >= NKEY) v[j][i] = -__builtin_inff(); m = fmaxf(m, v[j][i]); } }
        m = wave_max(m); float s = 0.f;
#pragma unroll
        for (int j = 0; j < 9; ++j)
#pragma unroll
            for (int i = 0; i < 4; ++i) { v[j][i] = __builtin_amdgcn_exp2f(v[j][i] - m); s += v[j][i]; }
        const float inv = 1.f / wave_sum(s);
#pragma unroll
        for (int j = 0; j < 9; ++j) { const int k = (lane + 64 * j) * 4; u32x2 o = {pk2(v[j][0] * inv, v[j][1] * inv), pk2(v[j][2] * inv, v[j][3] * inv)};
            *(u32x2*)(P + (size_t)R * NKP + k) = o; }
    }
    const bf16_t* dS = (const bf16_t*)(ws + WS_R1); bf16_t* Sst = (bf16_t*)(ws + WS_R2); const float* gam = fsm + F_GAMMA;
    for (int gid = (F.vcu * 8 + F.wave) * 64 + lane; gid < 4 * 512 * 64; gid += F.G * 512) {
        const int dq = gid & 63, e = (gid >> 6) & 511, h = gid >> 15;
        f32x4 st = {0.f, 0.f, 0.f, 0.f};
#pragma unroll 8
        for (int c = 0; c < 32; ++c) { const int hc = h * 32 + c; const size_t idx = ((size_t)hc * 512 + e) * 256 + dq * 4;
            const u32x2 w = *(const u32x2*)(dS + idx); const f32x4 g = *(const f32x4*)(gam + hc * 256 + dq * 4);
            u32x2 o = {pk2(st[0], st[1]), pk2(st[2], st[3])}; *(u32x2*)(Sst + idx) = o;
            st[0] = g[0] * st[0] + bflo(w.x); st[1] = g[1] * st[1] + bfhi(w.x); st[2] = g[2] * st[2] + bflo(w.y); st[3] = g[3] * st[3] + bfhi(w.y); }
        float* op = F.out + O_STP + ((size_t)h * 256 + dq * 4) * 512 + e;
        op[0] = st[0]; op[512] = st[1]; op[1024] = st[2]; op[1536] = st[3];
    }
}

__device__ __forceinline__ void p8_pc_convert(Frame& F) {
    const int gt = (F.vcu * 8 + F.wave) * 64 + F.lane, NGT = F.G * 512;
    const float* PCp = (const float*)(F.ws + WS_R1); bf16_t* PCb = (bf16_t*)(F.ws + WS_ZQK) + 8 * MiB;
    for (int i = gt; i < 16 * 256 * 64; i += NGT) { const size_t e = (size_t)i * 8; f32x4 a = {0.f, 0.f, 0.f, 0.f}, b = a;
#pragma unroll
        for (int ks = 0; ks < 3; ++ks) { const float* s = PCp + (size_t)ks * 16 * 256 * 512 + e; a += *(const f32x4*)s; b += *(const f32x4*)(s + 4); }
        u32x4 o = {pk2(a[0], a[1]), pk2(a[2], a[3]), pk2(b[0], b[1]), pk2(b[2], b[3])}; *(u32x4*)(PCb + e) = o; }
}

__device__ __forceinline__ void p9_ffn_weights(Frame& F) {
    LAS float* scr = (LAS float*)(F.lds + F.wave * 16384);
    const int gw = F.vcu * 8 + F.wave, NGW = F.G * 8, lane = F.lane, n = lane & 31;
    for (int it = gw; it < 16384; it += NGW) {
        if (it < 8192) { const int kb = it / 256, nb = it % 256; tr_item(F.in[20], DFF, (bf16_t*)(F.ws + WS_R1), 2048, kb * 64, nb * 32, nb * 32 + n, F.in[19], scr, lane); }
        else { const int r = it - 8192, kb = r / 64, nb = r % 64; tr_item(F.in[21], 2048, (bf16_t*)(F.ws + WS_R3), DFF, kb * 64, nb * 32, nb * 32 + n, nullptr, scr, lane); }
    }
}
__device__ __forceinline__ void p9_gla_sample(Frame& F) {
    unsigned char* ws = F.ws; float* fsm = (float*)(ws + WS_FSM);
    const bf16_t* ZQK = (const bf16_t*)(ws + WS_ZQK); bf16_t* ZV = (bf16_t*)(ws + WS_ZV); const bf16_t* ZM = (const bf16_t*)(ws + WS_ZM);
    const float* wa2 = F.in[15]; const float* ba_ = F.in[16]; const float* S0 = F.in[4];
    LAS float* alr_s = (LAS float*)F.lds;
    LAS float* qt_s = alr_s + 256;
    LAS float* kt_s = qt_s + 4096;
    LAS float* ke_s = kt_s + 4096;
    LAS float* gam_s = ke_s + 4096;
    LAS float* A_s = gam_s + 256;
    const int tid = F.tid;
    for (int un = F.vcu; un < 64; un += F.G) {
        const int b = un >> 2, h = un & 3; const int row0 = SEQ + b * 16;
        if (tid < 256) alr_s[tid] = bf2f(ZM[(size_t)(row0 + (tid >> 4)) * 256 + 64 + (tid & 15)]);
        __syncthreads();
        if (tid < 256) { const int d = tid; float bb[16]; float bc = 0.f; const float ba = ba_[h * 256 + d]; float wa[16];
#pragma unroll
            for (int r = 0; r < 16; ++r) wa[r] = wa2[r * 1024 + h * 256 + d];
#pragma unroll
            for (int t = 0; t < 16; ++t) { float x = ba;
#pragma unroll
                for (int r = 0; r < 16; ++r) x += alr_s[t * 16 + r] * wa[r];
                bc += logsig16(x); bb[t] = bc; }
#pragma unroll
            for (int t = 0; t < 16; ++t) { const size_t tr = (size_t)(row0 + t) * 2048;
                const float gq = bf2f(ZQK[tr + h * 256 + d]), gk = bf2f(ZQK[tr + 1024 + h * 256 + d]);
                qt_s[d * 16 + t] = gq * 0.0625f * __expf(bb[t]); kt_s[d * 16 + t] = gk * __expf(-bb[t]); ke_s[d * 16 + t] = gk * __expf(bc - bb[t]); }
            gam_s[d] = __expf(bc); }
        __syncthreads();
        if (tid < 256) { const int t = tid >> 4, s = tid & 15; float a = 0.f;
            for (int d = 0; d < 256; ++d) a += qt_s[d * 16 + t] * kt_s[d * 16 + s];
            A_s[tid] = (s <= t) ? a : 0.f; }
        __syncthreads();
        const int e = tid; float v[16], o[16];
#pragma unroll
        for (int t = 0; t < 16; ++t) v[t] = bf2f(ZV[(size_t)(row0 + t) * 2048 + h * 512 + e]);
#pragma unroll
        for (int t = 0; t < 16; ++t) { float a = 0.f;
#pragma unroll
            for (int s = 0; s < 16; ++s) a += A_s[t * 16 + s] * v[s];
            o[t] = a; }
        const float* sp = S0 + ((size_t)(b * 4 + h) * 256) * 512 + e; float* op = F.out + O_STS + ((size_t)(b * 4 + h) * 256) * 512 + e;
#pragma unroll 4
        for (int d = 0; d < 256; ++d) { const float s0 = sp[(size_t)d * 512]; float sn = gam_s[d] * s0;
            const LAS f32x4* q4 = (const LAS f32x4*)(qt_s + d * 16); const LAS f32x4* k4 = (const LAS f32x4*)(ke_s + d * 16);
#pragma unroll
            for (int j = 0; j < 4; ++j) { const f32x4 qv = q4[j], kv = k4[j];
#pragma unroll
                for (int i = 0; i < 4; ++i) { o[j * 4 + i] += qv[i] * s0; sn += kv[i] * v[j * 4 + i]; } }
            op[(size_t)d * 512] = sn; }
#pragma unroll
        for (int t = 0; t < 16; ++t) { ZV[(size_t)(row0 + t) * 2048 + h * 512 + e] = f2bf(o[t]);
            const float s = wave_sum(o[t] * o[t]); if (F.lane == 0) atomicAdd(fsm + F_SSQ_OG + (size_t)(row0 + t) * 4 + h, s); }
        __syncthreads();
    }
}

__device__ __forceinline__ void p10_mix(Frame& F) {
    const int gt = (F.vcu * 8 + F.wave) * 64 + F.lane, NGT = F.G * 512;
    unsigned char* ws = F.ws; const float* fsm = (const float*)(ws + WS_FSM); const float* gn = F.in[17];
    bf16_t* ZOG = (bf16_t*)(ws + WS_ZOG); const bf16_t* ZGM = (const bf16_t*)(ws + WS_ZGM); const bf16_t* ZGG = (const bf16_t*)(ws + WS_ZGG); const bf16_t* ZV = (const bf16_t*)(ws + WS_ZV);
    for (int i = gt; i < NTOK * 256; i += NGT) { const int t = i >> 8, c8 = (i & 255) * 8, hg = c8 >> 9; const size_t e = (size_t)t * 2048 + c8;
        const float inv = rsqrtf(fsm[F_SSQ_OG + (size_t)t * 4 + hg] * (1.f / 512.f) + EPS);
        const u32x4 wm = *(const u32x4*)(ZGM + e), wg = *(const u32x4*)(ZGG + e), wo = *(const u32x4*)(ZOG + e), wv = *(const u32x4*)(ZV + e);
        const f32x4 g0 = *(const f32x4*)(gn + (c8 & 511)), g1 = *(const f32x4*)(gn + (c8 & 511) + 4);
        const float m[8] = {bflo(wm.x), bfhi(wm.x), bflo(wm.y), bfhi(wm.y), bflo(wm.z), bfhi(wm.z), bflo(wm.w), bfhi(wm.w)};
        const float gg[8] = {bflo(wg.x), bfhi(wg.x), bflo(wg.y), bfhi(wg.y), bflo(wg.z), bfhi(wg.z), bflo(wg.w), bfhi(wg.w)};
        const float og[8] = {bflo(wo.x), bfhi(wo.x), bflo(wo.y), bfhi(wo.y), bflo(wo.z), bfhi(wo.z), bflo(wo.w), bfhi(wo.w)};
        const float ov[8] = {bflo(wv.x), bfhi(wv.x), bflo(wv.y), bfhi(wv.y), bflo(wv.z), bfhi(wv.z), bflo(wv.w), bfhi(wv.w)};
        const float gnv[8] = {g0[0], g0[1], g0[2], g0[3], g1[0], g1[1], g1[2], g1[3]};
        float r[8];
#pragma unroll
        for (int k = 0; k < 8; ++k) r[k] = m[k] + sigmoidf_(gg[k]) * (og[k] * sigmoidf_(og[k])) * (ov[k] * inv * gnv[k]);
        u32x4 o = {pk2(r[0], r[1]), pk2(r[2], r[3]), pk2(r[4], r[5]), pk2(r[6], r[7])}; *(u32x4*)(ZOG + e) = o; }
}

#ifndef N_LAUNCHES
#define N_LAUNCHES 1
#endif
constexpr int N_PHASES = 14;

__device__ __forceinline__ att::BlockRef att_ref(Frame& F, int h, int qb) {
    att::BlockRef r;
    r.Q = (const bf16_t*)(F.ws + WS_R1) + ((size_t)h * NTOK + (size_t)qb * 256) * 192;
    r.K = (const bf16_t*)(F.out + O_Y) + (size_t)h * SEQ * 192;
    r.V = (const bf16_t*)(F.ws + WS_R2) + (size_t)h * SEQ * 128;
    r.G = (bf16_t*)(F.ws + WS_ZGM) + (size_t)qb * 256 * 2048 + h * 128;
    r.qb = qb; return r;
}
__device__ __forceinline__ void p4_attention(Frame& F) {
    const int nblk = 512;
    int n = F.vcu * 2; if (n >= nblk) return;
    att::Seam S;
    att::BlockRef cur = att_ref(F, n >> 5, (n & 1) ? 31 - ((n >> 1) & 15) : ((n >> 1) & 15));
    att::prime(cur, (char*)F.lds, S);
    for (;;) {
        int nn = (n & 1) ? (n - 1 + 2 * F.G) : n + 1;
        const bool last = nn >= nblk;
        const att::BlockRef nxt = last ? cur : att_ref(F, nn >> 5, (nn & 1) ? 31 - ((nn >> 1) & 15) : ((nn >> 1) & 15));
        att::block(cur, nxt, (char*)F.lds, S);
        if (last) break;
        cur = nxt; n = nn;
    }
}

struct Args { const float* in[22]; float* out; unsigned char* ws; float freq[32]; int ph_lo, ph_hi, li, pad; };

__global__ void __launch_bounds__(512, 2) mega_fwd(Args args) {
    extern __shared__ __attribute__((aligned(16))) unsigned char lds_raw[];
    Frame F;
    F.lds = (LAS unsigned char*)lds_raw; F.ws = args.ws; F.out = args.out; F.in = args.in;
    F.tid = threadIdx.x; F.lane = F.tid & 63; F.wave = __builtin_amdgcn_readfirstlane(F.tid >> 6);
    F.G = gridDim.x; { const int bx = blockIdx.x; F.vcu = (F.G % 8 == 0) ? (bx % 8) * (F.G / 8) + bx / 8 : bx; }
    volatile LAS unsigned* MISC = (volatile LAS unsigned*)(F.lds + MISC_OFF);
    for (int u = F.tid; u < (LDS_BYTES - LDSCTL_OFF) / 4; u += 512) ((LAS unsigned*)(F.lds + LDSCTL_OFF))[u] = 0u;
    __syncthreads();
    XcdBarrier bar; bar.bar = (unsigned*)(F.ws + WS_CTL) + 4096; bar.x = 0; bar.st = nullptr;
    if (N_LAUNCHES == 1) bar = xcd_barrier_post((unsigned*)(F.ws + WS_CTL) + 4096, MISC + 8);
    EP ep; ep.ws = F.ws; ep.out = F.out; ep.xp = args.in[0]; ep.xs = args.in[1];
    const int lo = args.ph_lo, hi = args.ph_hi;
#ifndef PH_MASK
#define PH_MASK 0xffffffff
#endif
#define IN(k) ((((unsigned)PH_MASK >> (k)) & 1u) && lo <= (k) && (k) < hi)
#define SEAM(k) do { if (IN(k) && IN((k) + 1)) xcd_barrier(bar); { int t_ = threadIdx.x; asm volatile("" : "+v"(t_)); F.tid = t_; F.lane = t_ & 63; } } while (0)
    int rot = 0;
    if (IN(0)) {
        p0_prologue(F);
        { float* cs = (float*)(F.ws + WS_FSM) + F_ROPE; const int gt = (F.vcu * 8 + F.wave) * 64 + F.lane;
          for (int i = gt; i < SEQ * 32; i += F.G * 512) { const int p = i >> 5, k = i & 31;
              const float ang = (float)p * args.freq[k];
              const double xd = (double)ang; const double kq = __builtin_rint(xd * 0.63661977236758134308); const float r = (float)(xd - kq * 1.57079632679489661923);
              const float sr = __sinf(r), cr = __cosf(r); const int q = ((int)kq) & 3;
              const float c = (q == 0) ? cr : (q == 1) ? -sr : (q == 2) ? -cr : sr;
              const float s = (q == 0) ? sr : (q == 1) ? cr : (q == 2) ? -sr : -cr;
              cs[p * 64 + k] = c; cs[p * 64 + 32 + k] = s; } }
    }
    SEAM(0);
    if (IN(1)) { rot = 0; run_gemm<M_INPROJ>(F, ep, 33 * 45, 4096, 4096, 32, 32, rot); }
    SEAM(1);
    if (IN(2)) { rot = 0; run_gemm<M_QUP>(F, ep, 33 * 12, 2048, 1024, 8, 8, rot); run_gemm<M_KVUP>(F, ep, 33 * 16, 2048, 1024, 8, 8, rot); p2_ckv_krope(F); }
    SEAM(2);
    if (IN(3)) { p3_finalize_qk(F); p3_kcat_ct(F); p3_gla_prep(F); }
    SEAM(3);
    if (IN(4)) { rot = 0; p4_attention(F); run_gemm<M_QABS>(F, ep, 32, 512, 512, 4, 4, rot); run_gemm<M_CNORM>(F, ep, 144 * 8, 1280, 1024, 8, 8, rot); }
    SEAM(4);
    if (IN(5)) { rot = 0; run_gemm<M_S>(F, ep, 144, 1280, 1280, 10, 10, rot); run_gemm<M_GLA_A>(F, ep, 128, 512, 512, 4, 4, rot); run_gemm<M_GLA_DS>(F, ep, 256, 512, 512, 4, 4, rot); }
    SEAM(5);
    if (IN(6)) { p6_softmax_scan(F); }
    SEAM(6);
    if (IN(7)) { rot = 0; run_gemm<M_PC>(F, ep, 96, 4608, 4608, 12, 12, rot); run_gemm<M_GLA_O>(F, ep, 256, 512, 512, 8, 4, rot); }
    SEAM(7);
    if (IN(8)) { p8_pc_convert(F); }
    SEAM(8);
    if (IN(9)) { rot = 0; run_gemm<M_O>(F, ep, 16, 1024, 1024, 8, 8, rot); p9_gla_sample(F); p9_ffn_weights(F); }
    SEAM(9);
    if (IN(10)) { p10_mix(F); }
    SEAM(10);
    if (IN(11)) { rot = 0; run_gemm<M_WO>(F, ep, 33 * 8, 4096, 4096, 32, 32, rot); }
    SEAM(11);
    if (IN(12)) { rot = 0; run_gemm<M_UP>(F, ep, 33 * 32, 4096, 4096, 32, 32, rot); }
    SEAM(12);
    if (IN(13)) { rot = 0; run_gemm<M_DOWN>(F, ep, 33 * 8, 16384, 16384, 128, 128, rot); }
#undef IN
#undef SEAM
}

extern "C" void kernel_launch(void* const* d_in, const int* in_sizes, int n_in, void* d_out, int out_size, void* d_ws, size_t ws_size, hipStream_t stream) {
    static int grid = 0;
    if (grid == 0) {
        if (n_in != 22 || out_size != (int)O_END || ws_size < WS_END) { fprintf(stderr, "kernel_launch: unexpected shapes (n_in %d out %d ws %zu)\n", n_in, out_size, ws_size); grid = -1; return; }
        int dev = 0, cus = 0, per_cu = 0;
        if (hipGetDevice(&dev) != hipSuccess || hipDeviceGetAttribute(&cus, hipDeviceAttributeMultiprocessorCount, dev) != hipSuccess) { grid = -1; return; }
        if (hipFuncSetAttribute((const void*)mega_fwd, hipFuncAttributeMaxDynamicSharedMemorySize, LDS_BYTES) != hipSuccess) { fprintf(stderr, "kernel_launch: hipFuncSetAttribute failed\n"); grid = -1; return; }
        if (hipOccupancyMaxActiveBlocksPerMultiprocessor(&per_cu, (const void*)mega_fwd, 512, LDS_BYTES) != hipSuccess || per_cu < 1) { fprintf(stderr, "kernel_launch: occupancy query says %d blocks per CU\n", per_cu); (void)hipGetLastError(); grid = -1; return; }
        grid = cus;
    }
    if (grid < 0) return;
    (void)hipMemsetAsync((char*)d_ws + WS_CTL, 0, CTL_BYTES, stream);
    Args a{};
    for (int i = 0; i < 22; ++i) a.in[i] = (const float*)d_in[i];
    a.out = (float*)d_out; a.ws = (unsigned char*)d_ws;
    for (int k = 0; k < 32; ++k) a.freq[k] = powf(10000.f, -(float)k / 32.f);
    if (N_LAUNCHES == 1) { a.ph_lo = 0; a.ph_hi = N_PHASES; a.li = 0; hipLaunchKernelGGL(mega_fwd, dim3(grid), dim3(512), LDS_BYTES, stream, a); }
    else { for (int p = 0; p < N_PHASES; ++p) { a.ph_lo = p; a.ph_hi = p + 1; a.li = p; hipLaunchKernelGGL(mega_fwd, dim3(grid), dim3(512), LDS_BYTES, stream, a); } }
}
```

Baseline: 2.590 ms.

## Split-K the decode-row FFN/out-proj GEMMs, replace epilogue atomics with LDS reductions

Replaces the global atomicAdd row sum-of-squares accumulation in several GEMM epilogues with a block-level LDS reduction and plain stores into per-tile partial slots, which readers then sum. The 256 decode-sample rows of the WO/UP/DOWN GEMMs are split off into split-K GEMMs writing fp32 partial slabs, followed by new reduction phases, so the tall-skinny sample tile gets more parallelism. The GLA output GEMM's two-segment K loop is split into two GEMMs, the second accumulating onto the first's bf16 output. This adds three grid-wide phase barriers, extra workspace traffic for partials, an extra bf16 rounding in the GLA path, and compile-time probe hooks.

```diff
diff --git a/kernel.hip b/kernel.hip
--- a/kernel.hip
+++ b/kernel.hip
@@ -28,8 +28,8 @@
 constexpr size_t WS_WSM = 7 * MiB;
 constexpr size_t WS_ZL = 30 * MiB, WS_ZM = 47 * MiB, WS_ZQK = 52 * MiB, WS_ZV = 85 * MiB, WS_ZOG = 118 * MiB, WS_ZGM = 151 * MiB, WS_ZGG = 184 * MiB;
 constexpr size_t WS_R1 = 217 * MiB, WS_R2 = 267 * MiB, WS_R3 = 300 * MiB, WS_R4 = 345 * MiB, WS_R5 = 381 * MiB, WS_END = 413 * MiB;
-constexpr size_t F_SSQ_QL = 0, F_SSQ_KV = 8448, F_SSQ_X1 = 16896, F_KRSS = 25344, F_SSQ_QH = 33792, F_SSQ_K = F_SSQ_QH + 135168, F_SSQ_OG = F_SSQ_K + 135168,
-                 F_KNSS_C = F_SSQ_OG + 33792, F_KRSS_C = F_KNSS_C + 589824, F_GAMMA = F_KRSS_C + 36864, F_ZERO_END = F_GAMMA, F_ROPE = F_GAMMA + 32768, F_END = F_ROPE + 524288;
+constexpr size_t F_SSQ_QL = 0  , F_SSQ_KV = F_SSQ_QL + 16896  , F_SSQ_X1 = F_SSQ_KV + 16896  , F_KRSS = F_SSQ_X1 + 67584, F_SSQ_K = F_KRSS + 8448  ,
+                 F_SSQ_OG = F_SSQ_K + 135168  , F_KNSS_C = F_SSQ_OG + 67584, F_KRSS_C = F_KNSS_C + 589824, F_GAMMA = F_KRSS_C + 36864, F_ROPE = F_GAMMA + 32768, F_END = F_ROPE + 524288;
 static_assert(F_END * 4 <= 6 * MiB, "FSM");
 constexpr size_t W_UQ = 0, W_UKVG = W_UQ + 3072 * 512, W_KNP = W_UKVG + 4096 * 512, W_VP = W_KNP + 2048 * 512, W_KNABS = W_VP + 2048 * 512, W_O = W_KNABS + 16 * 512 * 256, W_END = W_O + 2048 * 2048;
 static_assert(W_END * 2 <= 23 * MiB, "WSM");
@@ -127,7 +127,7 @@
 __device__ __forceinline__ void stage_rc(int b, int& R, int& C) { const int st = b / 1024, sb = b % 1024, swz = sb ^ (((sb >> 9) & 1) << 5); R = (st >> 1) * 16 + swz / 64; C = (st & 1) * 32 + (swz % 64) / 2; }
 __device__ __forceinline__ int perm32(int rho) { const int n = rho >> 4, i = rho & 15; return 8 * (i >> 2) + 4 * n + (i & 3); }
 
-struct GUnit { const char* A; const char* B; ptrdiff_t dA, dB; int pm, pn, aux; };
+struct GUnit { const char* A; const char* B; int pm, pn, aux; };
 struct GCfg { unsigned lda, ldb; int nt, t1; };
 
 typedef f32x4 Acc[2][2][4][2];
@@ -136,7 +136,7 @@
 __device__ __forceinline__ void gemm_phase(LAS unsigned char* lds, const GCfg g, const Sched& S, const Epi& E) {
     int tid_ = threadIdx.x; asm volatile("" : "+v"(tid_));
     const int tid = tid_, wid = __builtin_amdgcn_readfirstlane(tid >> 6), lane = tid & 63, wr = wid >> 2, wc = wid & 3, fr = lane & 15, fq = lane >> 4;
-    const int nt = g.nt, t1 = g.t1;
+    const int nt = g.nt;
     unsigned voffA[2], voffB[2];
 #pragma unroll
     for (int i = 0; i < 2; ++i) { int R, C; stage_rc(tid * 16 + i * 8192, R, C); const int Rb = (R & ~31) + perm32(R & 31);
@@ -157,8 +157,8 @@
 #define PG8_WAIT_L(n) asm volatile("s_waitcnt lgkmcnt(" #n ")" ::: "memory")
 #define PG8_BAR __builtin_amdgcn_s_barrier()
 #define PG8_SCHED __builtin_amdgcn_sched_barrier(0)
-#define PG8_APTR(u, t) ((u).A + (ptrdiff_t)(t) * (ptrdiff_t)kstep + (((t) >= t1) ? (u).dA : (ptrdiff_t)0))
-#define PG8_BPTR(u, t) ((u).B + (ptrdiff_t)(t) * (ptrdiff_t)kstep + (((t) >= t1) ? (u).dB : (ptrdiff_t)0))
+#define PG8_APTR(u, t) ((u).A + (size_t)(t) * kstep)
+#define PG8_BPTR(u, t) ((u).B + (size_t)(t) * kstep)
     GUnit cur, nxt; int ui = 0;
     if (!S.next(0, cur)) return;
     Acc acc;
@@ -233,9 +233,10 @@
 }
 }
 
-enum { M_INPROJ = 0, M_QUP, M_KVUP, M_CNORM, M_QABS, M_S, M_PC, M_O, M_GLA_A, M_GLA_DS, M_GLA_O, M_WO, M_UP, M_DOWN };
-
-struct EP { unsigned char* ws; float* out; const float* xp; const float* xs; };
+enum { M_INPROJ = 0, M_QUP, M_KVUP, M_CNORM, M_QABS, M_S, M_PC, M_O, M_GLA_A, M_GLA_DS, M_GLA_O, M_GLA_O2, M_WO, M_UP, M_DOWN, M_WO_S, M_UP_S, M_DOWN_S };
+
+struct EP { unsigned char* ws; float* out; const float* xp; const float* xs; LAS unsigned char* lds; int dry; };
+constexpr int EPI_RED_OFF = 131072 + 1024;
 
 __device__ __forceinline__ u32x4 pack8(const f32x4 v0, const f32x4 v1) {
     u32x4 w; w.x = cvt_pk_bf16(v0[0], v0[1]); w.y = cvt_pk_bf16(v0[2], v0[3]); w.z = cvt_pk_bf16(v1[0], v1[1]); w.w = cvt_pk_bf16(v1[2], v1[3]); return w;
@@ -244,12 +245,37 @@
     return (a[0] * a[0] + a[1] * a[1]) + (a[2] * a[2] + a[3] * a[3]) + (b[0] * b[0] + b[1] * b[1]) + (b[2] * b[2] + b[3] * b[3]);
 }
 __device__ __forceinline__ float red_fq(float s) { s += __shfl_xor(s, 16); s += __shfl_xor(s, 32); return s; }
+
+
+__device__ __forceinline__ void epi_red_put(LAS unsigned char* lds, int slot, const float (&part)[2][4], int rt0, int wc, int fq) {
+    LAS float* red = (LAS float*)(lds + EPI_RED_OFF) + slot * 1024;
+    if (fq == 0) {
+#pragma unroll
+        for (int ai = 0; ai < 2; ++ai)
+#pragma unroll
+            for (int m = 0; m < 4; ++m) red[(rt0 + ai * 128 + m * 16) * 4 + wc] = part[ai][m];
+    }
+}
+__device__ __forceinline__ void epi_red_sync() { asm volatile("s_waitcnt lgkmcnt(0)" ::: "memory"); __builtin_amdgcn_s_barrier(); asm volatile("" ::: "memory"); }
+__device__ __forceinline__ float epi_red_get(LAS unsigned char* lds, int slot, int row) {
+    const LAS f32x4* red = (const LAS f32x4*)(lds + EPI_RED_OFF) + slot * 256; const f32x4 v = red[row]; return (v[0] + v[1]) + (v[2] + v[3]);
+}
 
 template <int MODE> struct Epi {
     EP p;
     __device__ __forceinline__ void operator()(const pg8::Acc& acc, const pg8::GUnit& u, int wr, int wc, int fr, int fq) const {
         unsigned char* ws = p.ws;
         float* fsm = (float*)(ws + WS_FSM);
+#ifdef PROBE
+        if (p.dry) {
+#pragma unroll
+            for (int a = 0; a < 2; ++a)
+#pragma unroll
+                for (int b = 0; b < 2; ++b)
+#pragma unroll
+                    for (int m = 0; m < 4; ++m) asm volatile("" :: "v"(acc[a][b][m][0]), "v"(acc[a][b][m][1]));
+            return; }
+#endif
         const int rt0 = wr * 64 + fr;
         const int ct0 = wc * 32 + 8 * fq;
         if constexpr (MODE == M_INPROJ) {
@@ -261,7 +287,7 @@
             else if (pn < 36) { base = (bf16_t*)(ws + WS_ZGM) + (pn - 28) * 256; ld = 2048; }
             else if (pn < 44) { base = (bf16_t*)(ws + WS_ZGG) + (pn - 36) * 256; ld = 2048; }
             else { base = (bf16_t*)(ws + WS_ZM); ld = 256; }
-            float* ssq = fsm + (pn < 2 ? F_SSQ_QL : F_SSQ_KV);
+            float part[2][4];
 #pragma unroll
             for (int ai = 0; ai < 2; ++ai)
 #pragma unroll
@@ -270,19 +296,20 @@
                     bf16_t* rowp = base + (size_t)row * ld + ct0;
                     *(u32x4*)(rowp) = pack8(acc[ai][0][m][0], acc[ai][0][m][1]);
                     *(u32x4*)(rowp + 128) = pack8(acc[ai][1][m][0], acc[ai][1][m][1]);
-                    if (pn < 4) {
-                        float s = sumsq8(acc[ai][0][m][0], acc[ai][0][m][1]) + sumsq8(acc[ai][1][m][0], acc[ai][1][m][1]);
-                        s = red_fq(s);
-                        if (fq == 0) atomicAdd(ssq + row, s);
-                    }
+                    part[ai][m] = red_fq(sumsq8(acc[ai][0][m][0], acc[ai][0][m][1]) + sumsq8(acc[ai][1][m][0], acc[ai][1][m][1]));
                 }
+            if (pn < 4) {
+                epi_red_put(p.lds, 0, part, rt0, wc, fq); epi_red_sync();
+                const int tid = threadIdx.x;
+                if (tid < 256) fsm[(pn < 2 ? F_SSQ_QL : F_SSQ_KV) + (size_t)(u.pm * 256 + tid) * 2 + (pn & 1)] = epi_red_get(p.lds, 0, tid);
+            }
         } else if constexpr (MODE == M_QUP) {
             bf16_t* Qp = (bf16_t*)(ws + WS_R1);
-            float* ssq = fsm + F_SSQ_QH;
+            float* ssq = (float*)((char*)(p.out + O_Y) + 56 * MiB);
 #pragma unroll
             for (int bj = 0; bj < 2; ++bj) {
                 const int c = u.pn * 256 + bj * 128 + ct0, h = c / 192, j = c - h * 192;
-                const int hw = (u.pn * 256 + bj * 128 + wc * 32) / 192;
+                const int grp = u.pn * 8 + bj * 4 + wc;
 #pragma unroll
                 for (int ai = 0; ai < 2; ++ai)
 #pragma unroll
@@ -290,39 +317,39 @@
                         const int row = u.pm * 256 + rt0 + ai * 128 + m * 16;
                         *(u32x4*)(Qp + ((size_t)h * NTOK + row) * 192 + j) = pack8(acc[ai][bj][m][0], acc[ai][bj][m][1]);
                         float s = red_fq(sumsq8(acc[ai][bj][m][0], acc[ai][bj][m][1]));
-                        if (fq == 0) atomicAdd(ssq + (size_t)row * 16 + hw, s);
+                        if (fq == 0) ssq[(size_t)row * 96 + grp] = s;
                     }
             }
         } else if constexpr (MODE == M_KVUP) {
             bf16_t* Kp = (bf16_t*)(p.out + O_Y); bf16_t* Vp = (bf16_t*)(ws + WS_R2);
             const float* ssq_kv = fsm + F_SSQ_KV; float* ssq_k = fsm + F_SSQ_K;
-            const int h = u.pn;
+            const int h = u.pn; float part[2][4];
 #pragma unroll
             for (int ai = 0; ai < 2; ++ai)
 #pragma unroll
                 for (int m = 0; m < 4; ++m) {
                     const int row = u.pm * 256 + rt0 + ai * 128 + m * 16;
-                    const float inv = rsqrtf(ssq_kv[row] * (1.f / 512.f) + EPS);
+                    const f32x2 sq = *(const f32x2*)(ssq_kv + (size_t)row * 2);
+                    const float inv = rsqrtf((sq[0] + sq[1]) * (1.f / 512.f) + EPS);
                     const f32x4 k0 = acc[ai][0][m][0] * inv, k1 = acc[ai][0][m][1] * inv, v0 = acc[ai][1][m][0] * inv, v1 = acc[ai][1][m][1] * inv;
                     if (row < SEQ) {
                         *(u32x4*)(Kp + ((size_t)h * SEQ + row) * 192 + ct0) = pack8(k0, k1);
                         *(u32x4*)(Vp + ((size_t)h * SEQ + row) * 128 + ct0) = pack8(v0, v1);
                     }
-                    float s = red_fq(sumsq8(k0, k1));
-                    if (fq == 0) atomicAdd(ssq_k + (size_t)row * 16 + h, s);
+                    part[ai][m] = red_fq(sumsq8(k0, k1));
                 }
+            epi_red_put(p.lds, 0, part, rt0, wc, fq); epi_red_sync();
+            { const int tid = threadIdx.x; if (tid < 256) ssq_k[(size_t)(u.pm * 256 + tid) * 16 + h] = epi_red_get(p.lds, 0, tid); }
         } else if constexpr (MODE == M_CNORM) {
-            float* knss = fsm + F_KNSS_C;
+            float* knss = fsm + F_KNSS_C; float part[2][2][4];
 #pragma unroll
             for (int bj = 0; bj < 2; ++bj)
 #pragma unroll
                 for (int ai = 0; ai < 2; ++ai)
 #pragma unroll
-                    for (int m = 0; m < 4; ++m) {
-                        const int row = u.pm * 256 + rt0 + ai * 128 + m * 16;
-                        float s = red_fq(sumsq8(acc[ai][bj][m][0], acc[ai][bj][m][1]));
-                        if (fq == 0) atomicAdd(knss + (size_t)row * 16 + u.pn * 2 + bj, s);
-                    }
+                    for (int m = 0; m < 4; ++m) part[bj][ai][m] = red_fq(sumsq8(acc[ai][bj][m][0], acc[ai][bj][m][1]));
+            epi_red_put(p.lds, 0, part[0], rt0, wc, fq); epi_red_put(p.lds, 1, part[1], rt0, wc, fq); epi_red_sync();
+            { const int tid = threadIdx.x, row = tid & 255, bj = tid >> 8; knss[(size_t)(u.pm * 256 + row) * 16 + u.pn * 2 + bj] = epi_red_get(p.lds, bj, row); }
         } else if constexpr (MODE == M_QABS) {
             bf16_t* Qcat = (bf16_t*)(p.out + O_Y) + 48 * MiB / 2;
             const int h = u.aux;
@@ -415,22 +442,32 @@
                     *(u32x4*)(rowp) = pack8(acc[ai][0][m][0], acc[ai][0][m][1]);
                     *(u32x4*)(rowp + 128) = pack8(acc[ai][1][m][0], acc[ai][1][m][1]);
                 }
-        } else if constexpr (MODE == M_GLA_O) {
+        } else if constexpr (MODE == M_GLA_O || MODE == M_GLA_O2) {
             bf16_t* Zv = (bf16_t*)(ws + WS_ZV); float* ssq = fsm + F_SSQ_OG;
-            const int h = u.aux >> 5, c = u.aux & 31;
+            const int h = u.aux >> 5, c = u.aux & 31; float part[2][4];
 #pragma unroll
             for (int ai = 0; ai < 2; ++ai)
 #pragma unroll
                 for (int m = 0; m < 4; ++m) {
                     const int t = c * 256 + rt0 + ai * 128 + m * 16;
                     bf16_t* rowp = Zv + (size_t)t * 2048 + h * 512 + u.pn * 256 + ct0;
-                    *(u32x4*)(rowp) = pack8(acc[ai][0][m][0], acc[ai][0][m][1]);
-                    *(u32x4*)(rowp + 128) = pack8(acc[ai][1][m][0], acc[ai][1][m][1]);
-                    float s = red_fq(sumsq8(acc[ai][0][m][0], acc[ai][0][m][1]) + sumsq8(acc[ai][1][m][0], acc[ai][1][m][1]));
-                    if (fq == 0) atomicAdd(ssq + (size_t)t * 4 + h, s);
+                    f32x4 a0 = acc[ai][0][m][0], a1 = acc[ai][0][m][1], b0 = acc[ai][1][m][0], b1 = acc[ai][1][m][1];
+                    if constexpr (MODE == M_GLA_O2) {
+                        const u32x4 wa = *(const u32x4*)(rowp), wb = *(const u32x4*)(rowp + 128);
+                        a0[0] += bflo(wa.x); a0[1] += bfhi(wa.x); a0[2] += bflo(wa.y); a0[3] += bfhi(wa.y); a1[0] += bflo(wa.z); a1[1] += bfhi(wa.z); a1[2] += bflo(wa.w); a1[3] += bfhi(wa.w);
+                        b0[0] += bflo(wb.x); b0[1] += bfhi(wb.x); b0[2] += bflo(wb.y); b0[3] += bfhi(wb.y); b1[0] += bflo(wb.z); b1[1] += bfhi(wb.z); b1[2] += bflo(wb.w); b1[3] += bfhi(wb.w);
+                    }
+                    *(u32x4*)(rowp) = pack8(a0, a1);
+                    *(u32x4*)(rowp + 128) = pack8(b0, b1);
+                    part[ai][m] = red_fq(sumsq8(a0, a1) + sumsq8(b0, b1));
+                    asm volatile("" ::: "memory");
                 }
+            if constexpr (MODE == M_GLA_O2) {
+                epi_red_put(p.lds, 0, part, rt0, wc, fq); epi_red_sync();
+                const int tid = threadIdx.x; if (tid < 256) ssq[((size_t)(c * 256 + tid) * 4 + h) * 2 + u.pn] = epi_red_get(p.lds, 0, tid);
+            }
         } else if constexpr (MODE == M_WO) {
-            float* Y = p.out + O_Y; bf16_t* x1b = (bf16_t*)(ws + WS_R2); float* ssq = fsm + F_SSQ_X1;
+            float* Y = p.out + O_Y; bf16_t* x1b = (bf16_t*)(ws + WS_R2); float* ssq = fsm + F_SSQ_X1; float part[2][4];
 #pragma unroll
             for (int ai = 0; ai < 2; ++ai)
 #pragma unroll
@@ -446,9 +483,10 @@
                         *(u32x4*)(x1b + (size_t)row * DM + u.pn * 256 + bj * 128 + ct0) = pack8(x0, x1);
                         s += sumsq8(x0, x1);
                     }
-                    s = red_fq(s);
-                    if (fq == 0) atomicAdd(ssq + row, s);
+                    part[ai][m] = red_fq(s);
                 }
+            epi_red_put(p.lds, 0, part, rt0, wc, fq); epi_red_sync();
+            { const int tid = threadIdx.x; if (tid < 256) ssq[(size_t)(u.pm * 256 + tid) * 8 + u.pn] = epi_red_get(p.lds, 0, tid); }
         } else if constexpr (MODE == M_UP) {
             bf16_t* Hb = (bf16_t*)(ws + WS_ZL); const float* ssq = fsm + F_SSQ_X1;
 #pragma unroll
@@ -456,7 +494,8 @@
 #pragma unroll
                 for (int m = 0; m < 4; ++m) {
                     const int row = u.pm * 256 + rt0 + ai * 128 + m * 16;
-                    const float inv2 = 1.f / (ssq[row] * (1.f / 2048.f) + EPS);
+                    const f32x4 q0 = *(const f32x4*)(ssq + (size_t)row * 8), q1 = *(const f32x4*)(ssq + (size_t)row * 8 + 4);
+                    const float inv2 = 1.f / (((q0[0] + q0[1]) + (q0[2] + q0[3]) + (q1[0] + q1[1]) + (q1[2] + q1[3])) * (1.f / 2048.f) + EPS);
 #pragma unroll
                     for (int bj = 0; bj < 2; ++bj) {
                         f32x4 a0 = acc[ai][bj][m][0], a1 = acc[ai][bj][m][1];
@@ -479,6 +518,17 @@
                         *(f32x4*)yp = y0; *(f32x4*)(yp + 4) = y1;
                     }
                 }
+        } else if constexpr (MODE == M_WO_S || MODE == M_UP_S || MODE == M_DOWN_S) {
+            constexpr int ld = (MODE == M_UP_S) ? DFF : DM;
+            float* slab = (float*)(ws + (MODE == M_UP_S ? WS_R5 : WS_R4)) + (size_t)u.aux * 256 * ld;
+#pragma unroll
+            for (int ai = 0; ai < 2; ++ai)
+#pragma unroll
+                for (int m = 0; m < 4; ++m) {
+                    float* rowp = slab + (size_t)(rt0 + ai * 128 + m * 16) * ld + u.pn * 256 + ct0;
+#pragma unroll
+                    for (int bj = 0; bj < 2; ++bj) { *(f32x4*)(rowp + bj * 128) = acc[ai][bj][m][0]; *(f32x4*)(rowp + bj * 128 + 4) = acc[ai][bj][m][1]; }
+                }
         }
     }
 };
@@ -487,7 +537,7 @@
     unsigned char* ws; float* out; int G, c, n;
     __device__ __forceinline__ bool next(int i, pg8::GUnit& u) const {
         const int L = i * G + c; if (L >= n) return false;
-        u.dA = 0; u.dB = 0; u.aux = 0;
+        u.aux = 0;
         if constexpr (MODE == M_INPROJ) {
             pg8::tile_of(L, 33, 45, u.pm, u.pn);
             u.A = (const char*)(ws + WS_R2) + (size_t)u.pm * 256 * 4096; u.B = (const char*)(ws + WS_R1) + (size_t)u.pn * 256 * 4096;
@@ -521,17 +571,27 @@
         } else if constexpr (MODE == M_GLA_O) {
             const int hc = L >> 1; u.pm = 0; u.pn = L & 1; u.aux = hc;
             u.A = (const char*)(ws + WS_ZQK) + (size_t)hc * 131072; u.B = (const char*)(out + O_STS) + ((size_t)hc * 512 + u.pn * 256) * 512;
-            { const char* A2 = (const char*)(ws + WS_ZL) + (size_t)hc * 131072; const char* B2 = (const char*)(ws + WS_R2) + ((size_t)hc * 512 + u.pn * 256) * 512;
-              u.dA = (A2 - 4 * 128) - u.A; u.dB = (B2 - 4 * 128) - u.B; }
+        } else if constexpr (MODE == M_GLA_O2) {
+            const int hc = L >> 1; u.pm = 0; u.pn = L & 1; u.aux = hc;
+            u.A = (const char*)(ws + WS_ZL) + (size_t)hc * 131072; u.B = (const char*)(ws + WS_R2) + ((size_t)hc * 512 + u.pn * 256) * 512;
         } else if constexpr (MODE == M_WO) {
-            pg8::tile_of(L, 33, 8, u.pm, u.pn);
+            pg8::tile_of(L, 32, 8, u.pm, u.pn);
             u.A = (const char*)(ws + WS_ZOG) + (size_t)u.pm * 256 * 4096; u.B = (const char*)(ws + WS_WSM) + (W_O + (size_t)u.pn * 256 * 2048) * 2;
         } else if constexpr (MODE == M_UP) {
-            pg8::tile_of(L, 33, 32, u.pm, u.pn);
+            pg8::tile_of(L, 32, 32, u.pm, u.pn);
             u.A = (const char*)(ws + WS_R2) + (size_t)u.pm * 256 * 4096; u.B = (const char*)(ws + WS_R1) + (size_t)u.pn * 256 * 4096;
         } else if constexpr (MODE == M_DOWN) {
-            pg8::tile_of(L, 33, 8, u.pm, u.pn);
+            pg8::tile_of(L, 32, 8, u.pm, u.pn);
             u.A = (const char*)(ws + WS_ZL) + (size_t)u.pm * 256 * 16384; u.B = (const char*)(ws + WS_R3) + (size_t)u.pn * 256 * 16384;
+        } else if constexpr (MODE == M_WO_S) {
+            u.pm = 0; u.pn = L & 7; u.aux = L >> 3;
+            u.A = (const char*)(ws + WS_ZOG) + (size_t)SEQ * 4096 + u.aux * 512; u.B = (const char*)(ws + WS_WSM) + (W_O + (size_t)u.pn * 256 * 2048) * 2 + u.aux * 512;
+        } else if constexpr (MODE == M_UP_S) {
+            u.pm = 0; u.pn = L & 31; u.aux = L >> 5;
+            u.A = (const char*)(ws + WS_R2) + (size_t)SEQ * 4096 + u.aux * 1024; u.B = (const char*)(ws + WS_R1) + (size_t)u.pn * 256 * 4096 + u.aux * 1024;
+        } else if constexpr (MODE == M_DOWN_S) {
+            u.pm = 0; u.pn = L & 7; u.aux = L >> 3;
+            u.A = (const char*)(ws + WS_ZL) + (size_t)SEQ * 16384 + u.aux * 1024; u.B = (const char*)(ws + WS_R3) + (size_t)u.pn * 256 * 16384 + u.aux * 1024;
         }
         return true;
     }
@@ -622,7 +682,7 @@
 #undef TRRD
 }
 
-struct BlockRef { const bf16_t* Q; const bf16_t* K; const bf16_t* V; bf16_t* G; int qb; };
+struct BlockRef { const bf16_t* Q; const bf16_t* K; const bf16_t* V; bf16_t* G; int qb; int dry; };
 struct Seam { bf16x8 qr[12]; bf16x8 st_v0, st_v1, st_k0, st_k1, st_k2; };
 
 #define VMW() asm volatile("s_waitcnt vmcnt(0)" ::: "memory")
@@ -703,7 +763,7 @@
             const float gate = bf2f(*gp);
             const float v = o[d0][r] * rli[r] * sigmoidf_(gate);
             const float vn = __shfl_xor(v, 1);
-            if ((r32 & 1) == 0) *(unsigned*)gp = cvtpk(v, vn); } }
+            if ((r32 & 1) == 0 && !cur.dry) *(unsigned*)gp = cvtpk(v, vn); } }
     __syncthreads();
 #undef RESC
 #undef KBASE
@@ -754,7 +814,6 @@
     const int gw = F.vcu * 8 + F.wave, NGW = F.G * 8, lane = F.lane;
     const int gt = gw * 64 + lane, NGT = NGW * 64;
     unsigned char* ws = F.ws; bf16_t* wsm = (bf16_t*)(ws + WS_WSM); float* fsm = (float*)(ws + WS_FSM);
-    for (int i = gt; i < (int)F_ZERO_END; i += NGT) fsm[i] = 0.f;
     {
         const float* g = F.in[5]; bf16_t* hb = (bf16_t*)(ws + WS_R2);
         for (int row = gw; row < NTOK; row += NGW) {
@@ -796,7 +855,7 @@
     const bf16_t* ZL = (const bf16_t*)(ws + WS_ZL); const bf16_t* ZM = (const bf16_t*)(ws + WS_ZM);
     const float* gkv = F.in[9]; const float* cs = fsm + F_ROPE;
     for (int t = gw; t < NTOK; t += NGW) {
-        const float inv = rsqrtf(fsm[F_SSQ_KV + t] * (1.f / 512.f) + EPS);
+        const float inv = rsqrtf((fsm[F_SSQ_KV + 2 * t] + fsm[F_SSQ_KV + 2 * t + 1]) * (1.f / 512.f) + EPS);
         const u32x4 w = *(const u32x4*)(ZL + (size_t)t * 1024 + 512 + lane * 8);
         const f32x4 g0 = *(const f32x4*)(gkv + lane * 8), g1 = *(const f32x4*)(gkv + lane * 8 + 4);
         f32x4 o0, o1;
@@ -824,10 +883,13 @@
     bf16_t* Qp = (bf16_t*)(ws + WS_R1); bf16_t* Kp = (bf16_t*)(F.out + O_Y);
     bf16_t* Qcat = (bf16_t*)(F.out + O_Y) + 48 * MiB / 2; bf16_t* QnA = (bf16_t*)(F.out + O_Y) + 53 * MiB / 2;
     const float* gqn = F.in[11]; const float* gqr = F.in[12]; const float* gkn = F.in[13]; const float* gkr = F.in[14];
+    const float* ssq_qg = (const float*)((const char*)(F.out + O_Y) + 56 * MiB);
     for (int p = gw * 2 + (lane >> 5); p < NTOK * 16; p += NGW * 2) {
         const int t = p >> 4, h = p & 15;
-        const float al = rsqrtf(fsm[F_SSQ_QL + t] * (1.f / 512.f) + EPS);
-        const float invq = rsqrtf(al * al * fsm[F_SSQ_QH + p] * (1.f / 192.f) + EPS);
+        const float al = rsqrtf((fsm[F_SSQ_QL + 2 * t] + fsm[F_SSQ_QL + 2 * t + 1]) * (1.f / 512.f) + EPS);
+        const float* qg = ssq_qg + (size_t)t * 96 + h * 6;
+        const float ssq_h = ((qg[0] + qg[1]) + (qg[2] + qg[3])) + (qg[4] + qg[5]);
+        const float invq = rsqrtf(al * al * ssq_h * (1.f / 192.f) + EPS);
         const float sc = al * invq * MLA_SCALE * LOG2E;
         bf16_t* q = Qp + ((size_t)h * NTOK + t) * 192;
         const int r = t - SEQ, b = r >> 4, qi = r & 15;
@@ -1079,7 +1141,12 @@
             op[(size_t)d * 512] = sn; }
 #pragma unroll
         for (int t = 0; t < 16; ++t) { ZV[(size_t)(row0 + t) * 2048 + h * 512 + e] = f2bf(o[t]);
-            const float s = wave_sum(o[t] * o[t]); if (F.lane == 0) atomicAdd(fsm + F_SSQ_OG + (size_t)(row0 + t) * 4 + h, s); }
+            const float s = wave_sum(o[t] * o[t]); if (F.lane == 0) alr_s[t * 8 + F.wave] = s; }
+        __syncthreads();
+        if (tid < 16) { float s = 0.f;
+#pragma unroll
+            for (int w = 0; w < 8; ++w) s += alr_s[tid * 8 + w];
+            fsm[F_SSQ_OG + ((size_t)(row0 + tid) * 4 + h) * 2] = s; fsm[F_SSQ_OG + ((size_t)(row0 + tid) * 4 + h) * 2 + 1] = 0.f; }
         __syncthreads();
     }
 }
@@ -1089,7 +1156,7 @@
     unsigned char* ws = F.ws; const float* fsm = (const float*)(ws + WS_FSM); const float* gn = F.in[17];
     bf16_t* ZOG = (bf16_t*)(ws + WS_ZOG); const bf16_t* ZGM = (const bf16_t*)(ws + WS_ZGM); const bf16_t* ZGG = (const bf16_t*)(ws + WS_ZGG); const bf16_t* ZV = (const bf16_t*)(ws + WS_ZV);
     for (int i = gt; i < NTOK * 256; i += NGT) { const int t = i >> 8, c8 = (i & 255) * 8, hg = c8 >> 9; const size_t e = (size_t)t * 2048 + c8;
-        const float inv = rsqrtf(fsm[F_SSQ_OG + (size_t)t * 4 + hg] * (1.f / 512.f) + EPS);
+        const float inv = rsqrtf((fsm[F_SSQ_OG + ((size_t)t * 4 + hg) * 2] + fsm[F_SSQ_OG + ((size_t)t * 4 + hg) * 2 + 1]) * (1.f / 512.f) + EPS);
         const u32x4 wm = *(const u32x4*)(ZGM + e), wg = *(const u32x4*)(ZGG + e), wo = *(const u32x4*)(ZOG + e), wv = *(const u32x4*)(ZV + e);
         const f32x4 g0 = *(const f32x4*)(gn + (c8 & 511)), g1 = *(const f32x4*)(gn + (c8 & 511) + 4);
         const float m[8] = {bflo(wm.x), bfhi(wm.x), bflo(wm.y), bfhi(wm.y), bflo(wm.z), bfhi(wm.z), bflo(wm.w), bfhi(wm.w)};
@@ -1103,36 +1170,73 @@
         u32x4 o = {pk2(r[0], r[1]), pk2(r[2], r[3]), pk2(r[4], r[5]), pk2(r[6], r[7])}; *(u32x4*)(ZOG + e) = o; }
 }
 
+__device__ __forceinline__ void t_reduce_wo(Frame& F) {
+    const int gw = F.vcu * 8 + F.wave, NGW = F.G * 8, lane = F.lane;
+    float* fsm = (float*)(F.ws + WS_FSM); const float* Yp = (const float*)(F.ws + WS_R4); bf16_t* x1b = (bf16_t*)(F.ws + WS_R2);
+    for (int r = gw; r < NSAMP; r += NGW) { float ss = 0.f;
+#pragma unroll
+        for (int j = 0; j < 4; ++j) { const int c = (lane + 64 * j) * 8; const float* xr = F.in[1] + (size_t)r * DM + c;
+            f32x4 a = *(const f32x4*)xr, b = *(const f32x4*)(xr + 4);
+#pragma unroll
+            for (int ks = 0; ks < 8; ++ks) { const float* s = Yp + ((size_t)ks * 256 + r) * DM + c; a += *(const f32x4*)s; b += *(const f32x4*)(s + 4); }
+            float* yp = F.out + O_Y + (size_t)(SEQ + r) * DM + c; *(f32x4*)yp = a; *(f32x4*)(yp + 4) = b;
+            u32x4 o = {pk2(a[0], a[1]), pk2(a[2], a[3]), pk2(b[0], b[1]), pk2(b[2], b[3])}; *(u32x4*)(x1b + (size_t)(SEQ + r) * DM + c) = o;
+            ss += (a[0] * a[0] + a[1] * a[1]) + (a[2] * a[2] + a[3] * a[3]) + (b[0] * b[0] + b[1] * b[1]) + (b[2] * b[2] + b[3] * b[3]); }
+        ss = wave_sum(ss);
+        if (lane < 8) fsm[F_SSQ_X1 + (size_t)(SEQ + r) * 8 + lane] = lane == 0 ? ss : 0.f; }
+}
+__device__ __forceinline__ void t_reduce_up(Frame& F) {
+    const int gt = (F.vcu * 8 + F.wave) * 64 + F.lane, NGT = F.G * 512;
+    const float* fsm = (const float*)(F.ws + WS_FSM); const float* U = (const float*)(F.ws + WS_R5); bf16_t* Hb = (bf16_t*)(F.ws + WS_ZL);
+    for (int i = gt; i < NSAMP * 1024; i += NGT) { const int r = i >> 10, c = (i & 1023) * 8;
+        const float inv2 = 1.f / (fsm[F_SSQ_X1 + (size_t)(SEQ + r) * 8] * (1.f / 2048.f) + EPS);
+        f32x4 a = {0.f, 0.f, 0.f, 0.f}, b = a;
+#pragma unroll
+        for (int ks = 0; ks < 4; ++ks) { const float* s = U + ((size_t)ks * 256 + r) * DFF + c; a += *(const f32x4*)s; b += *(const f32x4*)(s + 4); }
+#pragma unroll
+        for (int k = 0; k < 4; ++k) { const float x = fmaxf(a[k], 0.f), y = fmaxf(b[k], 0.f); a[k] = x * x * inv2; b[k] = y * y * inv2; }
+        u32x4 o = {pk2(a[0], a[1]), pk2(a[2], a[3]), pk2(b[0], b[1]), pk2(b[2], b[3])}; *(u32x4*)(Hb + (size_t)(SEQ + r) * DFF + c) = o; }
+}
+__device__ __forceinline__ void t_reduce_down(Frame& F) {
+    const int gt = (F.vcu * 8 + F.wave) * 64 + F.lane, NGT = F.G * 512;
+    const float* Dp = (const float*)(F.ws + WS_R4);
+    for (int i = gt; i < NSAMP * 256; i += NGT) { const int r = i >> 8, c = (i & 255) * 8;
+        float* yp = F.out + O_Y + (size_t)(SEQ + r) * DM + c; f32x4 a = *(const f32x4*)yp, b = *(const f32x4*)(yp + 4);
+#pragma unroll
+        for (int ks = 0; ks < 16; ++ks) { const float* s = Dp + ((size_t)ks * 256 + r) * DM + c; a += *(const f32x4*)s; b += *(const f32x4*)(s + 4); }
+        *(f32x4*)yp = a; *(f32x4*)(yp + 4) = b; }
+}
+
 #ifndef N_LAUNCHES
 #define N_LAUNCHES 1
 #endif
-constexpr int N_PHASES = 14;
-
-__device__ __forceinline__ att::BlockRef att_ref(Frame& F, int h, int qb) {
+constexpr int N_PHASES = 17;
+
+__device__ __forceinline__ att::BlockRef att_ref(Frame& F, int h, int qb, int dry) {
     att::BlockRef r;
     r.Q = (const bf16_t*)(F.ws + WS_R1) + ((size_t)h * NTOK + (size_t)qb * 256) * 192;
     r.K = (const bf16_t*)(F.out + O_Y) + (size_t)h * SEQ * 192;
     r.V = (const bf16_t*)(F.ws + WS_R2) + (size_t)h * SEQ * 128;
     r.G = (bf16_t*)(F.ws + WS_ZGM) + (size_t)qb * 256 * 2048 + h * 128;
-    r.qb = qb; return r;
-}
-__device__ __forceinline__ void p4_attention(Frame& F) {
+    r.qb = qb; r.dry = dry; return r;
+}
+__device__ __forceinline__ void p4_attention(Frame& F, int dry) {
     const int nblk = 512;
     int n = F.vcu * 2; if (n >= nblk) return;
     att::Seam S;
-    att::BlockRef cur = att_ref(F, n >> 5, (n & 1) ? 31 - ((n >> 1) & 15) : ((n >> 1) & 15));
+    att::BlockRef cur = att_ref(F, n >> 5, (n & 1) ? 31 - ((n >> 1) & 15) : ((n >> 1) & 15), dry);
     att::prime(cur, (char*)F.lds, S);
     for (;;) {
         int nn = (n & 1) ? (n - 1 + 2 * F.G) : n + 1;
         const bool last = nn >= nblk;
-        const att::BlockRef nxt = last ? cur : att_ref(F, nn >> 5, (nn & 1) ? 31 - ((nn >> 1) & 15) : ((nn >> 1) & 15));
+        const att::BlockRef nxt = last ? cur : att_ref(F, nn >> 5, (nn & 1) ? 31 - ((nn >> 1) & 15) : ((nn >> 1) & 15), dry);
         att::block(cur, nxt, (char*)F.lds, S);
         if (last) break;
         cur = nxt; n = nn;
     }
 }
 
-struct Args { const float* in[22]; float* out; unsigned char* ws; float freq[32]; int ph_lo, ph_hi, li, pad; };
+struct Args { const float* in[22]; float* out; unsigned char* ws; float freq[32]; int ph_lo, ph_hi, li, probe; };
 
 __global__ void __launch_bounds__(512, 2) mega_fwd(Args args) {
     extern __shared__ __attribute__((aligned(16))) unsigned char lds_raw[];
@@ -1145,7 +1249,7 @@
     __syncthreads();
     XcdBarrier bar; bar.bar = (unsigned*)(F.ws + WS_CTL) + 4096; bar.x = 0; bar.st = nullptr;
     if (N_LAUNCHES == 1) bar = xcd_barrier_post((unsigned*)(F.ws + WS_CTL) + 4096, MISC + 8);
-    EP ep; ep.ws = F.ws; ep.out = F.out; ep.xp = args.in[0]; ep.xs = args.in[1];
+    EP ep; ep.ws = F.ws; ep.out = F.out; ep.xp = args.in[0]; ep.xs = args.in[1]; ep.lds = F.lds; ep.dry = 0;
     const int lo = args.ph_lo, hi = args.ph_hi;
 #ifndef PH_MASK
 #define PH_MASK 0xffffffff
@@ -1164,32 +1268,67 @@
               const float s = (q == 0) ? sr : (q == 1) ? cr : (q == 2) ? -sr : -cr;
               cs[p * 64 + k] = c; cs[p * 64 + 32 + k] = s; } }
     }
+#if defined(PROBE) && (PROBE & 4)
+    if (IN(0) && args.probe) { p0_prologue(F); }
+#endif
+#if defined(PROBE) && (PROBE & 64)
+    if (args.probe) { for (int i = 0; i < 10; ++i) xcd_barrier(bar); }
+#endif
     SEAM(0);
-    if (IN(1)) { rot = 0; run_gemm<M_INPROJ>(F, ep, 33 * 45, 4096, 4096, 32, 32, rot); }
+    if (IN(1)) { rot = 0; run_gemm<M_INPROJ>(F, ep, 33 * 45, 4096, 4096, 32, 32, rot);
+#if defined(PROBE) && (PROBE & 1)
+        if (args.probe) { EP ed = ep; ed.dry = args.probe; rot = 0; run_gemm<M_INPROJ>(F, ed, 33 * 45, 4096, 4096, 32, 32, rot); }
+#endif
+    }
     SEAM(1);
     if (IN(2)) { rot = 0; run_gemm<M_QUP>(F, ep, 33 * 12, 2048, 1024, 8, 8, rot); run_gemm<M_KVUP>(F, ep, 33 * 16, 2048, 1024, 8, 8, rot); p2_ckv_krope(F); }
+#if defined(PROBE) && (PROBE & 128)
+    if (IN(2) && args.probe) { EP ed = ep; ed.dry = args.probe; rot = 0; run_gemm<M_QUP>(F, ed, 33 * 12, 2048, 1024, 8, 8, rot); run_gemm<M_KVUP>(F, ed, 33 * 16, 2048, 1024, 8, 8, rot);
+        run_gemm<M_CNORM>(F, ed, 144 * 8, 1280, 1024, 8, 8, rot); }
+#endif
     SEAM(2);
     if (IN(3)) { p3_finalize_qk(F); p3_kcat_ct(F); p3_gla_prep(F); }
+#if defined(PROBE) && (PROBE & 8)
+    if (IN(3) && args.probe) { p3_kcat_ct(F); }
+#endif
+#if defined(PROBE) && (PROBE & 256)
+    if (IN(3) && args.probe) { p3_gla_prep(F); }
+#endif
     SEAM(3);
-    if (IN(4)) { rot = 0; p4_attention(F); run_gemm<M_QABS>(F, ep, 32, 512, 512, 4, 4, rot); run_gemm<M_CNORM>(F, ep, 144 * 8, 1280, 1024, 8, 8, rot); }
+#if defined(PROBE) && (PROBE & 2)
+    if (IN(4) && args.probe) { p4_attention(F, args.probe); }
+#endif
+    if (IN(4)) { rot = 0; p4_attention(F, 0); run_gemm<M_QABS>(F, ep, 32, 512, 512, 4, 4, rot); run_gemm<M_CNORM>(F, ep, 144 * 8, 1280, 1024, 8, 8, rot); }
     SEAM(4);
     if (IN(5)) { rot = 0; run_gemm<M_S>(F, ep, 144, 1280, 1280, 10, 10, rot); run_gemm<M_GLA_A>(F, ep, 128, 512, 512, 4, 4, rot); run_gemm<M_GLA_DS>(F, ep, 256, 512, 512, 4, 4, rot); }
     SEAM(5);
     if (IN(6)) { p6_softmax_scan(F); }
+#if defined(PROBE) && (PROBE & 16)
+    if (IN(6) && args.probe) { p6_softmax_scan(F); }
+#endif
     SEAM(6);
-    if (IN(7)) { rot = 0; run_gemm<M_PC>(F, ep, 96, 4608, 4608, 12, 12, rot); run_gemm<M_GLA_O>(F, ep, 256, 512, 512, 8, 4, rot); }
+    if (IN(7)) { rot = 0; run_gemm<M_PC>(F, ep, 96, 4608, 4608, 12, 12, rot); { int r2 = rot; run_gemm<M_GLA_O>(F, ep, 256, 512, 512, 4, 4, r2); } run_gemm<M_GLA_O2>(F, ep, 256, 512, 512, 4, 4, rot);     }
     SEAM(7);
     if (IN(8)) { p8_pc_convert(F); }
     SEAM(8);
     if (IN(9)) { rot = 0; run_gemm<M_O>(F, ep, 16, 1024, 1024, 8, 8, rot); p9_gla_sample(F); p9_ffn_weights(F); }
+#if defined(PROBE) && (PROBE & 32)
+    if (IN(9) && args.probe) { p9_ffn_weights(F); }
+#endif
     SEAM(9);
     if (IN(10)) { p10_mix(F); }
     SEAM(10);
-    if (IN(11)) { rot = 0; run_gemm<M_WO>(F, ep, 33 * 8, 4096, 4096, 32, 32, rot); }
+    if (IN(11)) { rot = 0; run_gemm<M_WO_S>(F, ep, 64, 4096, 4096, 4, 4, rot); run_gemm<M_WO>(F, ep, 32 * 8, 4096, 4096, 32, 32, rot); }
     SEAM(11);
-    if (IN(12)) { rot = 0; run_gemm<M_UP>(F, ep, 33 * 32, 4096, 4096, 32, 32, rot); }
+    if (IN(12)) { t_reduce_wo(F); }
     SEAM(12);
-    if (IN(13)) { rot = 0; run_gemm<M_DOWN>(F, ep, 33 * 8, 16384, 16384, 128, 128, rot); }
+    if (IN(13)) { rot = 0; run_gemm<M_UP_S>(F, ep, 128, 4096, 4096, 8, 8, rot); run_gemm<M_UP>(F, ep, 32 * 32, 4096, 4096, 32, 32, rot); }
+    SEAM(13);
+    if (IN(14)) { t_reduce_up(F); }
+    SEAM(14);
+    if (IN(15)) { rot = 0; run_gemm<M_DOWN_S>(F, ep, 128, 16384, 16384, 8, 8, rot); run_gemm<M_DOWN>(F, ep, 32 * 8, 16384, 16384, 128, 128, rot); }
+    SEAM(15);
+    if (IN(16)) { t_reduce_down(F); }
 #undef IN
 #undef SEAM
 }
@@ -1209,6 +1348,9 @@
     Args a{};
     for (int i = 0; i < 22; ++i) a.in[i] = (const float*)d_in[i];
     a.out = (float*)d_out; a.ws = (unsigned char*)d_ws;
+#ifdef PROBE
+    a.probe = 1;
+#endif
     for (int k = 0; k < 32; ++k) a.freq[k] = powf(10000.f, -(float)k / 32.f);
     if (N_LAUNCHES == 1) { a.ph_lo = 0; a.ph_hi = N_PHASES; a.li = 0; hipLaunchKernelGGL(mega_fwd, dim3(grid), dim3(512), LDS_BYTES, stream, a); }
     else { for (int p = 0; p < N_PHASES; ++p) { a.ph_lo = p; a.ph_hi = p + 1; a.li = p; hipLaunchKernelGGL(mega_fwd, dim3(grid), dim3(512), LDS_BYTES, stream, a); } }
```

Result: faster. 2.330 ms (-10.1%).
